# Kernel optimization log

Hardware: AMD Instinct MI355X
Metric: run time of the kernel (lower is better)

## Reference

```python
"""Two layers of a hybrid decoder trunk (parallel GLA / chunked gMLP / sliding-window sink attention
branches merged by learned sigmoid gates, then a SwiGLU FFN; adaLN conditioning; ALiBi) run for
two request groups that share the same weights.

Inputs:
  x_prompt (BATCH, SEQ, D_MODEL), x_sample (DEC_BATCH, DEC_SEQ, D_MODEL)
  c_prompt (BATCH, D_MODEL), c_sample (DEC_BATCH, D_MODEL)
  state_gla   (DEPTH, DEC_BATCH, GLA_HEADS, GLA_DK, GLA_DV)   recurrent GLA matrix state
  cache_swa_k (DEPTH, DEC_BATCH, min(WINDOW, PAST_LEN), SWA_HKV, SWA_HD)  last window K rows
  cache_swa_v (DEPTH, DEC_BATCH, min(WINDOW, PAST_LEN), SWA_HKV, SWA_HD)  last window V rows
  weights with a leading DEPTH axis.
Output tuple:
  y_prompt            (BATCH, SEQ, D_MODEL)
  y_sample            (DEC_BATCH, DEC_SEQ, D_MODEL)
  state_gla_prompt    (DEPTH, BATCH, GLA_HEADS, GLA_DK, GLA_DV)      final GLA state after the prompt
  state_gla_sample    (DEPTH, DEC_BATCH, GLA_HEADS, GLA_DK, GLA_DV)  updated GLA state
  cache_swa_k_prompt  (DEPTH, BATCH, min(WINDOW, SEQ), SWA_HKV, SWA_HD)  last window K rows of the prompt
  cache_swa_v_prompt  (DEPTH, BATCH, min(WINDOW, SEQ), SWA_HKV, SWA_HD)
  cache_swa_k_sample  (DEPTH, DEC_BATCH, DEC_SEQ, SWA_HKV, SWA_HD)   new K rows (to append to window buffer)
  cache_swa_v_sample  (DEPTH, DEC_BATCH, DEC_SEQ, SWA_HKV, SWA_HD)
  state_gmlp_v_sample (DEPTH, DEC_BATCH, DEC_SEQ, GM_WIDTH)         normalised v rows of the open gMLP chunk
"""
import jax, jax.numpy as jnp
from jax import lax
import numpy as np

D_MODEL = 2048
BATCH = 2
SEQ = 4096
DEPTH = 2
DEC_BATCH = 128
DEC_SEQ = 1
PAST_LEN = 8192

GLA_HEADS = 4
GLA_DK = 256
GLA_DV = 512
GLA_KEY = GLA_HEADS * GLA_DK
GLA_VAL = GLA_HEADS * GLA_DV
GLA_RANK = 16
GLA_GATE_NORM = 16.0
GLA_CHUNK = 16
GM_WIDTH = 1024
GM_GROUPS = 4
GM_GW = GM_WIDTH // GM_GROUPS
GM_CHUNK = 128
SWA_HQ = 16
SWA_HKV = 4
SWA_G = SWA_HQ // SWA_HKV
SWA_HD = 64
WINDOW = 128
FFN_HIDDEN = ((8 * D_MODEL // 3 + 255) // 256) * 256
N_BRANCH = 3
IN_WIDTHS = (GLA_KEY, GLA_KEY, GLA_VAL, GLA_VAL, GLA_RANK,
             GM_WIDTH, GM_WIDTH,
             SWA_HQ * SWA_HD, SWA_HKV * SWA_HD, SWA_HKV * SWA_HD,
             N_BRANCH * D_MODEL)
IN_WIDTH = sum(IN_WIDTHS)
EPS = 1e-6
NEG_BIG = -1e30


def _split_points():
    return [int(v) for v in np.cumsum(np.array(IN_WIDTHS))[:-1]]


def _rmsnorm(x, w):
    xf = x.astype(jnp.float32)
    y = xf * lax.rsqrt(jnp.mean(xf * xf, axis=-1, keepdims=True) + EPS)
    return (y * w.astype(jnp.float32)).astype(x.dtype)


def _layernorm(x, w, b):
    xf = x.astype(jnp.float32)
    mu = jnp.mean(xf, axis=-1, keepdims=True)
    var = jnp.mean(jnp.square(xf - mu), axis=-1, keepdims=True)
    y = (xf - mu) * lax.rsqrt(var + EPS)
    return (y * w.astype(jnp.float32) + b.astype(jnp.float32)).astype(x.dtype)


def _alibi_slopes():
    return jnp.exp2(-8.0 * jnp.arange(1, SWA_HQ + 1, dtype=jnp.float32) / SWA_HQ)


def _gla_chunked(q, k, v, gk, s0):
    """Exact per-token GLA recurrence S_t = diag(exp(gk_t)) S_{t-1} + k_t v_t^T, o_t = q_t S_t,
    evaluated in blocks of GLA_CHUNK positions. q,k,gk (B,T,H,DK), v (B,T,H,DV), s0 (B,H,DK,DV)."""
    B, T, H, _ = q.shape
    C = min(GLA_CHUNK, T)
    N = T // C

    def blocks(a):
        return a.astype(jnp.float32).reshape(B, N, C, H, a.shape[-1]).transpose(1, 0, 3, 2, 4)

    causal = jnp.tril(jnp.ones((C, C), dtype=bool))

    def step(S, inp):
        qc, kc, vc, gc = inp
        b = jnp.cumsum(gc, axis=-2)
        bl = b[:, :, -1:, :]
        q_in = qc * jnp.exp(b)
        a = jnp.einsum('bhtd,bhsd->bhts', q_in, kc * jnp.exp(-b))
        a = jnp.where(causal, a, 0.0)
        o = jnp.einsum('bhts,bhsv->bhtv', a, vc) + jnp.einsum('bhtd,bhdv->bhtv', q_in, S)
        S = jnp.exp(bl[:, :, 0, :])[..., None] * S + jnp.einsum('bhsd,bhsv->bhdv', kc * jnp.exp(bl - b), vc)
        return S, o

    S, o = lax.scan(step, s0.astype(jnp.float32), (blocks(q), blocks(k), blocks(v), blocks(gk)))
    o = o.transpose(1, 0, 3, 2, 4).reshape(B, T, H, GLA_DV)
    return o.astype(v.dtype), S


def _gla_recurrent(q, k, v, gk, s0):
    """Per-token GLA recurrence starting from carried state s0 (B,H,DK,DV)."""
    def step(S, inp):
        qt, kt, vt, gt = inp
        S = jnp.exp(gt)[..., None] * S + kt[..., None] * vt[..., None, :]
        return S, jnp.einsum('bhd,bhdv->bhv', qt, S)

    xs = tuple(a.astype(jnp.float32).transpose(1, 0, 2, 3) for a in (q, k, v, gk))
    S, o = lax.scan(step, s0.astype(jnp.float32), xs)
    return o.transpose(1, 0, 2, 3).astype(v.dtype), S


def _spatial_gate(u, v, ws, bs, nw, nb):
    """gMLP spatial gating over 128-position chunks: gelu(u) * (W_s LN(gelu(v)) + b), W_s causal per group.
    u, v (B,T,GM_WIDTH); ws (GM_GROUPS,GM_CHUNK,GM_CHUNK); bs (GM_GROUPS,GM_CHUNK)."""
    B, T, _ = u.shape
    C = min(GM_CHUNK, T)
    N = T // C
    u = jax.nn.gelu(u)
    v = _layernorm(jax.nn.gelu(v), nw, nb)
    vb = v.reshape(B, N, C, GM_GROUPS, GM_GW)
    w_m = jnp.where(jnp.tril(jnp.ones((C, C), dtype=bool)), ws[:, :C, :C], 0.0)
    mixed = jnp.einsum('gts,bnsgc->bntgc', w_m, vb) + bs[:, :C].T[None, None, :, :, None]
    return u * mixed.reshape(B, T, GM_WIDTH), v


def _sink_attention(q, k, v, dist, valid, sinks):
    """Softmax attention with ALiBi and a learned per-head sink logit.
    q (B,N,Q,HKV,G,HD); k,v (B,N,K,HKV,HD); dist, valid (N or 1, Q, K); sinks (HQ,)."""
    slopes = _alibi_slopes().reshape(SWA_HKV, SWA_G)[None, None, :, :, None, None]
    s = jnp.einsum('bnqkgd,bnskd->bnkgqs', q, k).astype(jnp.float32) * (SWA_HD ** -0.5)
    s = s - slopes * dist.astype(jnp.float32)[None, :, None, None]
    s = jnp.where(valid[None, :, None, None], s, NEG_BIG)
    sink = sinks.astype(jnp.float32).reshape(SWA_HKV, SWA_G)[None, None, :, :, None, None]
    m = jnp.maximum(jnp.max(s, axis=-1, keepdims=True), sink)
    p = jnp.exp(s - m)
    probs = p / (jnp.sum(p, axis=-1, keepdims=True) + jnp.exp(sink - m))
    return jnp.einsum('bnkgqs,bnskd->bnqkgd', probs.astype(v.dtype), v)


def _swa_prompt(q, k, v, sinks):
    """Banded blocks of WINDOW queries; each block reads the previous and its own key block."""
    B, T = q.shape[:2]
    W = WINDOW
    N = T // W
    qb = q.reshape(B, N, W, SWA_HKV, SWA_G, SWA_HD)
    kb = k.reshape(B, N, W, SWA_HKV, SWA_HD)
    vb = v.reshape(B, N, W, SWA_HKV, SWA_HD)
    kcat = jnp.concatenate([jnp.concatenate([jnp.zeros_like(kb[:, :1]), kb[:, :-1]], axis=1), kb], axis=2)
    vcat = jnp.concatenate([jnp.concatenate([jnp.zeros_like(vb[:, :1]), vb[:, :-1]], axis=1), vb], axis=2)
    i = jnp.arange(W)[:, None]
    j = jnp.arange(2 * W)[None, :]
    dist = (W + i - j)[None]
    keypos = jnp.arange(N)[:, None, None] * W - W + j[None]
    valid = (dist >= 0) & (dist < WINDOW) & (keypos >= 0)
    o = _sink_attention(qb, kcat, vcat, dist, valid, sinks)
    return o.reshape(B, T, SWA_HQ * SWA_HD)


def _swa_sample(q, k, v, kbuf, vbuf, sinks):
    """New tokens at positions PAST_LEN.. read the window buffer plus themselves."""
    B, S = q.shape[:2]
    Wb = kbuf.shape[1]
    kcat = jnp.concatenate([kbuf.astype(k.dtype), k], axis=1)[:, None]
    vcat = jnp.concatenate([vbuf.astype(v.dtype), v], axis=1)[:, None]
    qb = q.reshape(B, 1, S, SWA_HKV, SWA_G, SWA_HD)
    dist = (jnp.arange(S)[:, None] + Wb - jnp.arange(Wb + S)[None, :])[None]
    valid = (dist >= 0) & (dist < WINDOW)
    o = _sink_attention(qb, kcat, vcat, dist, valid, sinks)
    return o.reshape(B, S, SWA_HQ * SWA_HD)


def _mixer_block(h, p, gla_s0, kbuf, vbuf):
    B, T, _ = h.shape
    z = h @ p['w_in']
    qa, ka, va, ga, lra, ub, vb, qc, kc, vc, gates = jnp.split(z, _split_points(), axis=-1)
    gk = jax.nn.log_sigmoid(lra @ p['w_gk2'] + p['b_gk']) / GLA_GATE_NORM
    qa = qa.reshape(B, T, GLA_HEADS, GLA_DK) * (GLA_DK ** -0.5)
    ka = ka.reshape(B, T, GLA_HEADS, GLA_DK)
    va = va.reshape(B, T, GLA_HEADS, GLA_DV)
    gk = gk.reshape(B, T, GLA_HEADS, GLA_DK)
    if gla_s0 is None:
        s0 = jnp.zeros((B, GLA_HEADS, GLA_DK, GLA_DV), jnp.float32)
        oa, s_new = _gla_chunked(qa, ka, va, gk, s0)
    else:
        oa, s_new = _gla_recurrent(qa, ka, va, gk, gla_s0)
    oa = _rmsnorm(oa, p['gla_norm_w']) * jax.nn.silu(ga.reshape(B, T, GLA_HEADS, GLA_DV))
    oa = oa.reshape(B, T, GLA_VAL)
    ob, v_gm = _spatial_gate(ub, vb, p['gm_ws'], p['gm_bs'], p['gm_norm_w'], p['gm_norm_b'])
    qc = qc.reshape(B, T, SWA_HQ, SWA_HD)
    kc = kc.reshape(B, T, SWA_HKV, SWA_HD)
    vc = vc.reshape(B, T, SWA_HKV, SWA_HD)
    if kbuf is None:
        oc = _swa_prompt(qc, kc, vc, p['swa_sinks'])
        keep = min(WINDOW, T)
        k_rows, v_rows = kc[:, T - keep:], vc[:, T - keep:]
    else:
        oc = _swa_sample(qc, kc, vc, kbuf, vbuf, p['swa_sinks'])
        k_rows, v_rows = kc, vc
    g_a, g_b, g_c = jnp.split(jax.nn.sigmoid(gates), N_BRANCH, axis=-1)
    merged = g_a * (oa @ p['w_pa']) + g_b * (ob @ p['w_pb']) + g_c * (oc @ p['w_pc'])
    return merged @ p['w_o'], s_new, k_rows, v_rows, v_gm


def _layer(x, c, p, gla_s0, kbuf, vbuf):
    mod = (jax.nn.silu(c) @ p['w_ada'] + p['b_ada'])[:, None, :]
    sh1, sc1, g1, sh2, sc2, g2 = jnp.split(mod, 6, axis=-1)
    h = _rmsnorm(x, p['norm1_w']) * (1.0 + sc1) + sh1
    mix, s_new, k_rows, v_rows, v_gm = _mixer_block(h, p, gla_s0, kbuf, vbuf)
    x = x + g1 * mix
    h2 = _rmsnorm(x, p['norm2_w']) * (1.0 + sc2) + sh2
    a, b = jnp.split(h2 @ p['w_ffn_in'], 2, axis=-1)
    x = x + g2 * ((jax.nn.silu(a) * b) @ p['w_ffn_out'])
    return x, s_new, k_rows, v_rows, v_gm


def setup_inputs(seed: int = 0) -> dict:
    key = jax.random.key(seed)
    ks = jax.random.split(key, 32)

    def nrm(k, shape, scale):
        return jax.random.normal(k, shape, jnp.float32) * scale

    D = D_MODEL
    wb = min(WINDOW, PAST_LEN)
    return {
        'x_prompt': nrm(ks[0], (BATCH, SEQ, D), 1.0),
        'x_sample': nrm(ks[1], (DEC_BATCH, DEC_SEQ, D), 1.0),
        'c_prompt': nrm(ks[2], (BATCH, D), 1.0),
        'c_sample': nrm(ks[3], (DEC_BATCH, D), 1.0),
        'state_gla': nrm(ks[4], (DEPTH, DEC_BATCH, GLA_HEADS, GLA_DK, GLA_DV), 0.5),
        'cache_swa_k': nrm(ks[5], (DEPTH, DEC_BATCH, wb, SWA_HKV, SWA_HD), 1.0),
        'cache_swa_v': nrm(ks[6], (DEPTH, DEC_BATCH, wb, SWA_HKV, SWA_HD), 1.0),
        'w_ada': nrm(ks[7], (DEPTH, D, 6 * D), 0.5 * D ** -0.5),
        'b_ada': nrm(ks[8], (DEPTH, 6 * D), 0.01),
        'norm1_w': 1.0 + nrm(ks[9], (DEPTH, D), 0.02),
        'norm2_w': 1.0 + nrm(ks[10], (DEPTH, D), 0.02),
        'w_in': nrm(ks[11], (DEPTH, D, IN_WIDTH), D ** -0.5),
        'w_gk2': nrm(ks[12], (DEPTH, GLA_RANK, GLA_KEY), GLA_RANK ** -0.5),
        'b_gk': nrm(ks[13], (DEPTH, GLA_KEY), 0.01),
        'gla_norm_w': 1.0 + nrm(ks[14], (DEPTH, GLA_DV), 0.02),
        'gm_norm_w': 1.0 + nrm(ks[15], (DEPTH, GM_WIDTH), 0.02),
        'gm_norm_b': nrm(ks[16], (DEPTH, GM_WIDTH), 0.01),
        'gm_ws': nrm(ks[17], (DEPTH, GM_GROUPS, GM_CHUNK, GM_CHUNK), 0.5 * GM_CHUNK ** -0.5),
        'gm_bs': 1.0 + nrm(ks[18], (DEPTH, GM_GROUPS, GM_CHUNK), 0.02),
        'swa_sinks': nrm(ks[19], (DEPTH, SWA_HQ), 1.0),
        'w_pa': nrm(ks[20], (DEPTH, GLA_VAL, D), GLA_VAL ** -0.5),
        'w_pb': nrm(ks[21], (DEPTH, GM_WIDTH, D), GM_WIDTH ** -0.5),
        'w_pc': nrm(ks[22], (DEPTH, SWA_HQ * SWA_HD, D), (SWA_HQ * SWA_HD) ** -0.5),
        'w_o': nrm(ks[23], (DEPTH, D, D), D ** -0.5),
        'w_ffn_in': nrm(ks[24], (DEPTH, D, 2 * FFN_HIDDEN), D ** -0.5),
        'w_ffn_out': nrm(ks[25], (DEPTH, FFN_HIDDEN, D), FFN_HIDDEN ** -0.5),
        'final_norm_w': 1.0 + nrm(ks[26], (D,), 0.02),
    }


def reference(x_prompt, x_sample, c_prompt, c_sample, state_gla, cache_swa_k, cache_swa_v,
              w_ada, b_ada, norm1_w, norm2_w, w_in, w_gk2, b_gk, gla_norm_w, gm_norm_w, gm_norm_b,
              gm_ws, gm_bs, swa_sinks, w_pa, w_pb, w_pc, w_o, w_ffn_in, w_ffn_out, final_norm_w):
    xp, xs = x_prompt, x_sample
    gla_p, gla_s, kp, vp, ksm, vsm, gmv_s = [], [], [], [], [], [], []
    for l in range(DEPTH):
        p = {'w_ada': w_ada[l], 'b_ada': b_ada[l], 'norm1_w': norm1_w[l], 'norm2_w': norm2_w[l],
             'w_in': w_in[l], 'w_gk2': w_gk2[l], 'b_gk': b_gk[l], 'gla_norm_w': gla_norm_w[l],
             'gm_norm_w': gm_norm_w[l], 'gm_norm_b': gm_norm_b[l], 'gm_ws': gm_ws[l], 'gm_bs': gm_bs[l],
             'swa_sinks': swa_sinks[l], 'w_pa': w_pa[l], 'w_pb': w_pb[l], 'w_pc': w_pc[l], 'w_o': w_o[l],
             'w_ffn_in': w_ffn_in[l], 'w_ffn_out': w_ffn_out[l]}
        xp, s_p, k_p, v_p, _ = _layer(xp, c_prompt, p, None, None, None)
        xs, s_s, k_s, v_s, gv_s = _layer(xs, c_sample, p, state_gla[l], cache_swa_k[l], cache_swa_v[l])
        gla_p.append(s_p)
        gla_s.append(s_s)
        kp.append(k_p)
        vp.append(v_p)
        ksm.append(k_s)
        vsm.append(v_s)
        gmv_s.append(gv_s)
    y_prompt = _rmsnorm(xp, final_norm_w)
    y_sample = _rmsnorm(xs, final_norm_w)
    state_gla_prompt = jnp.stack(gla_p, axis=0)
    state_gla_sample = jnp.stack(gla_s, axis=0)
    cache_swa_k_prompt = jnp.stack(kp, axis=0)
    cache_swa_v_prompt = jnp.stack(vp, axis=0)
    cache_swa_k_sample = jnp.stack(ksm, axis=0)
    cache_swa_v_sample = jnp.stack(vsm, axis=0)
    state_gmlp_v_sample = jnp.stack(gmv_s, axis=0)
    return (y_prompt, y_sample, state_gla_prompt, state_gla_sample, cache_swa_k_prompt, cache_swa_v_prompt,
            cache_swa_k_sample, cache_swa_v_sample, state_gmlp_v_sample)
```

## Files before the change

### kernel.hip

```cpp
#include <hip/hip_runtime.h>
#include <cstdio>
#include <cstdint>
namespace pg8 {
#define PG8_LAS __attribute__((address_space(3)))
typedef unsigned short bf16_t;
typedef short bf16x8 __attribute__((ext_vector_type(8)));
typedef float f32x4 __attribute__((ext_vector_type(4)));
typedef unsigned u32x4 __attribute__((ext_vector_type(4)));
constexpr int BM = 256, BK = 64, HALF = 128, HTB = HALF * BK * 2  , STAGE_BYTES = 8 * HTB, NXCD = 8, WGM = 8;

__host__ __device__ __forceinline__ int lds_byte(int r, int c) { const int st = (r >> 4) * 2 + (c >> 5), rr = r & 15, cc = c & 31, ob = rr * 64 + cc * 2; return st * 1024 + (ob ^ (((ob >> 9) & 1) << 5)); }
__host__ __device__ __forceinline__ void stage_rc(int b, int& R, int& C) { const int st = b / 1024, sb = b % 1024, swz = sb ^ (((sb >> 9) & 1) << 5); R = (st >> 1) * 16 + swz / 64; C = (st & 1) * 32 + (swz % 64) / 2; }
__host__ __device__ __forceinline__ int perm32(int rho) { const int n = rho >> 4, i = rho & 15; return 8 * (i >> 2) + 4 * n + (i & 3); }

struct Unit { int pm, pn, kt0, nt; };
struct Gemm { const bf16_t* A; const bf16_t* Bt; int M, N, K, ld; };

struct StaticOrder {
    int nM, nN, nwg, G, c, ntf;
    __host__ __device__ __forceinline__ void init(int M, int N, int G_, int c_, int K) { nM = M / BM; nN = N / BM; nwg = nM * nN; G = G_; c = c_; ntf = K / BK; }
    __host__ __device__ __forceinline__ bool next(int i, Unit& u) const {
        const long L = (long)i * G + c; if (L >= nwg) return false;
        int wgid = (int)L; { const int q = nwg / NXCD, r = nwg % NXCD, xcd = wgid % NXCD, off = wgid / NXCD; wgid = (xcd < r ? xcd * (q + 1) : r * (q + 1) + (xcd - r) * q) + off; }
        const int nig = WGM * nN, gid = wgid / nig, fm = gid * WGM, gsz = (nM - fm) < WGM ? (nM - fm) : WGM;
        u.pm = fm + ((wgid % nig) % gsz); u.pn = (wgid % nig) / gsz; u.kt0 = 0; u.nt = ntf; return true;
    }
    __device__ __forceinline__ void a_ready(const Unit&) const {}
    __device__ __forceinline__ void done(const Unit&) const {}
};
struct MiniOrder {
    StaticOrder main; int nmini, ntm;
    __host__ __device__ __forceinline__ void init(int G_, int c_, int K, int ntm_, int var = 0) { main.init(32 * BM, 2048, G_, c_, K); ntm = ntm_; nmini = (var & 4) ? 0 : 8 * ((K / BK) / ntm_); }
    __host__ __device__ __forceinline__ bool next(int i, Unit& u) const {
        const bool has_mini = main.c < nmini;
        if (has_mini && i == 0) { const int m = main.c; u.pm = 32; u.pn = m & 7; u.kt0 = ntm * (m >> 3); u.nt = ntm; return true; }
        return main.next(has_mini ? i - 1 : i, u);
    }
    __device__ __forceinline__ void a_ready(const Unit&) const {}
    __device__ __forceinline__ void done(const Unit&) const {}
};


typedef __bf16 bf16x2_t __attribute__((ext_vector_type(2)));
__device__ __forceinline__ unsigned cvt_pk_bf16(float lo, float hi) { bf16x2_t v; v[0] = (__bf16)lo; v[1] = (__bf16)hi; return __builtin_bit_cast(unsigned, v); }
typedef float f32x2 __attribute__((ext_vector_type(2)));
__device__ __forceinline__ f32x2 gelu_pk(f32x2 v) {
    const f32x2 av = __builtin_elementwise_abs(v), d = av * 0.2316418882f + 1.0f;
    f32x2 t; t.x = __builtin_amdgcn_rcpf(d.x); t.y = __builtin_amdgcn_rcpf(d.y);
    f32x2 q = t * 0.5307027145f + (-0.7265760135f); q = q * t + 0.7107068705f; q = q * t + (-0.142248368f); q = q * t + 0.127414796f; q = q * t;
    const f32x2 s = (v * v) * (-0.72134752044f);
    f32x2 e; e.x = __builtin_amdgcn_exp2f(s.x); e.y = __builtin_amdgcn_exp2f(s.y);
    const f32x2 m = v * (q * e), r = v - m;
    f32x2 o; o.x = v.x < 0.f ? m.x : r.x; o.y = v.y < 0.f ? m.y : r.y; return o;
}

template <int ACT  > struct EpiBf16 {
    static constexpr bool PERM = true, AFTER_DRAIN = false, HAS_HOOK = false; static_assert(ACT == 0 || ACT == 1, "EpiBf16: ACT is 0 (none) or 1 (gelu_pk)");
    bf16_t* O; int ldc; const float* bias; int split_cols; size_t split_stride; float scale0;
    __device__ __forceinline__ void operator()(const f32x4 (&acc)[2][2][4][2], const Unit& u, int wr, int wc, int fr, int fq) const {
        const int row0 = u.pm * BM + wr * 64 + fr; int colt = u.pn * BM; bf16_t* base = O;
        float sc = 1.f; if (split_cols) { const int t = colt / split_cols; base += (size_t)t * split_stride; colt -= t * split_cols; if (t == 0) sc = scale0; }
        const int col0 = colt + wc * 32 + 8 * fq, bcol0 = u.pn * BM + wc * 32 + 8 * fq;
        f32x4 bv[2][2];
#pragma unroll
        for (int bj = 0; bj < 2; ++bj)
#pragma unroll
            for (int n = 0; n < 2; ++n) bv[bj][n] = bias ? *(const f32x4*)(bias + bcol0 + bj * HALF + 4 * n) : (f32x4){0.f, 0.f, 0.f, 0.f};
#pragma unroll
        for (int ai = 0; ai < 2; ++ai)
#pragma unroll
            for (int m = 0; m < 4; ++m) { bf16_t* rowp = base + (size_t)(row0 + ai * HALF + m * 16) * ldc + col0;
#pragma unroll
                for (int bj = 0; bj < 2; ++bj) { f32x4 v0 = acc[ai][bj][m][0] + bv[bj][0], v1 = acc[ai][bj][m][1] + bv[bj][1];
                    if (ACT == 1) { f32x2 a = gelu_pk((f32x2){v0[0], v0[1]}), b = gelu_pk((f32x2){v0[2], v0[3]}), c = gelu_pk((f32x2){v1[0], v1[1]}), d = gelu_pk((f32x2){v1[2], v1[3]});
                        v0 = (f32x4){a.x, a.y, b.x, b.y}; v1 = (f32x4){c.x, c.y, d.x, d.y}; }
                    v0 = v0 * sc; v1 = v1 * sc; u32x4 w; w.x = cvt_pk_bf16(v0[0], v0[1]); w.y = cvt_pk_bf16(v0[2], v0[3]); w.z = cvt_pk_bf16(v1[0], v1[1]); w.w = cvt_pk_bf16(v1[2], v1[3]);
                    *(u32x4*)(rowp + bj * HALF) = w; } }
    }
};
struct EpiF32 {
    static constexpr bool PERM = false, AFTER_DRAIN = false, HAS_HOOK = false;
    float* C; int ldc; const float* bias;
    __device__ __forceinline__ void operator()(const f32x4 (&acc)[2][2][4][2], const Unit& u, int wr, int wc, int fr, int fq) const {
        const int row0 = u.pm * BM + wr * 64 + fr, col0 = u.pn * BM + wc * 32 + 4 * fq;
        f32x4 bv[2][2];
#pragma unroll
        for (int bj = 0; bj < 2; ++bj)
#pragma unroll
            for (int n = 0; n < 2; ++n) bv[bj][n] = bias ? *(const f32x4*)(bias + col0 + bj * HALF + n * 16) : (f32x4){0.f, 0.f, 0.f, 0.f};
#pragma unroll
        for (int ai = 0; ai < 2; ++ai)
#pragma unroll
            for (int m = 0; m < 4; ++m) { float* rowp = C + (size_t)(row0 + ai * HALF + m * 16) * ldc + col0;
#pragma unroll
                for (int bj = 0; bj < 2; ++bj)
#pragma unroll
                    for (int n = 0; n < 2; ++n) *(f32x4*)(rowp + bj * HALF + n * 16) = acc[ai][bj][m][n] + bv[bj][n]; }
    }
};
__device__ __forceinline__ float bf_lo(unsigned w) { return __uint_as_float(w << 16); }
__device__ __forceinline__ float bf_hi(unsigned w) { return __uint_as_float(w & 0xffff0000u); }
__device__ __forceinline__ float fsigmoid(float x) { return __builtin_amdgcn_rcpf(1.0f + __expf(-x)); }
__device__ __forceinline__ float fsilu(float x) { return x * fsigmoid(x); }
__device__ __forceinline__ int batch_of_row(int row) { return row < 4096 ? 0 : (row < 8192 ? 1 : (row - 8192 < 128 ? row - 8190 : 129)); }
typedef unsigned u32x2 __attribute__((ext_vector_type(2)));

struct EpiZ {
    static constexpr bool PERM = true, AFTER_DRAIN = false, HAS_HOOK = false;
    bf16_t* O; int ldc; int gate_pn0; int var;
    __device__ __forceinline__ void operator()(const f32x4 (&acc)[2][2][4][2], const Unit& u, int wr, int wc, int fr, int fq) const {
        if (var & 1) return;
        const int row0 = u.pm * BM + wr * 64 + fr, col0 = u.pn * BM + wc * 32 + 8 * fq; const bool gt = (u.pn >= gate_pn0) && !(var & 2);
#pragma unroll
        for (int ai = 0; ai < 2; ++ai)
#pragma unroll
            for (int m = 0; m < 4; ++m) { bf16_t* rowp = O + (size_t)(row0 + ai * HALF + m * 16) * ldc + col0;
#pragma unroll
                for (int bj = 0; bj < 2; ++bj) { f32x4 v0 = acc[ai][bj][m][0], v1 = acc[ai][bj][m][1];
                    if (gt) {
#pragma unroll
                        for (int j = 0; j < 4; ++j) { v0[j] = 1.0f + __expf(-fminf(fmaxf(v0[j], -40.f), 40.f)); v1[j] = 1.0f + __expf(-fminf(fmaxf(v1[j], -40.f), 40.f)); } }
                    u32x4 w; w.x = cvt_pk_bf16(v0[0], v0[1]); w.y = cvt_pk_bf16(v0[2], v0[3]); w.z = cvt_pk_bf16(v1[0], v1[1]); w.w = cvt_pk_bf16(v1[2], v1[3]);
                    *(u32x4*)(rowp + bj * HALF) = w; } }
    }
};
struct EpiProjR {
    static constexpr bool PERM = true, AFTER_DRAIN = false, HAS_HOOK = true;
    const bf16_t* Z; int ldz; int gcol0; float* PART; bf16_t* MG; int mp0; int var;
    __device__ __forceinline__ bool hook_at(const Unit& u, int t) const { return u.nt == 64 && (t == 32 || t == 48) && !(var & 2); }
    __device__ __forceinline__ void hook(f32x4 (&acc)[2][2][4][2], const Unit& u, int t, int wr, int wc, int fr, int fq) const {
        int row0 = u.pm * BM + wr * 64 + fr, col0 = u.pn * BM + wc * 32 + 8 * fq; asm volatile("" : "+v"(row0), "+v"(col0));
        const int gp = gcol0 + (t == 32 ? 0 : 2048);
#pragma unroll
        for (int ai = 0; ai < 2; ++ai) {
            u32x4 gprev[4][2], gnext[4][2];
#pragma unroll
            for (int m = 0; m < 4; ++m) { const bf16_t* zp = Z + (size_t)(row0 + ai * HALF + m * 16) * ldz + gp + col0;
#pragma unroll
                for (int bj = 0; bj < 2; ++bj) { gprev[m][bj] = *(const u32x4*)(zp + bj * HALF); gnext[m][bj] = *(const u32x4*)(zp + 2048 + bj * HALF); } }
#pragma unroll
            for (int m = 0; m < 4; ++m)
#pragma unroll
                for (int bj = 0; bj < 2; ++bj) { const u32x4 gpv = gprev[m][bj], gnx = gnext[m][bj];
                    f32x4 r0, r1; r0[0] = bf_lo(gnx.x) * __builtin_amdgcn_rcpf(bf_lo(gpv.x)); r0[1] = bf_hi(gnx.x) * __builtin_amdgcn_rcpf(bf_hi(gpv.x));
                    r0[2] = bf_lo(gnx.y) * __builtin_amdgcn_rcpf(bf_lo(gpv.y)); r0[3] = bf_hi(gnx.y) * __builtin_amdgcn_rcpf(bf_hi(gpv.y));
                    r1[0] = bf_lo(gnx.z) * __builtin_amdgcn_rcpf(bf_lo(gpv.z)); r1[1] = bf_hi(gnx.z) * __builtin_amdgcn_rcpf(bf_hi(gpv.z));
                    r1[2] = bf_lo(gnx.w) * __builtin_amdgcn_rcpf(bf_lo(gpv.w)); r1[3] = bf_hi(gnx.w) * __builtin_amdgcn_rcpf(bf_hi(gpv.w));
                    acc[ai][bj][m][0] = acc[ai][bj][m][0] * r0; acc[ai][bj][m][1] = acc[ai][bj][m][1] * r1; }
            asm volatile("" ::: "memory"); }
        asm volatile("s_waitcnt vmcnt(0)" ::: "memory");
    }
    __device__ __forceinline__ void operator()(const f32x4 (&acc)[2][2][4][2], const Unit& u, int wr, int wc, int fr, int fq) const {
        if (var & 1) return;
        int row0 = u.pm * BM + wr * 64 + fr, col0 = u.pn * BM + wc * 32 + 8 * fq; asm volatile("" : "+v"(row0), "+v"(col0));
        const bool mini = u.nt != 64; const int br = mini ? (u.kt0 < 32 ? 0 : (u.kt0 < 48 ? 1 : 2)) : 2;
#pragma unroll
        for (int ai = 0; ai < 2; ++ai) {
            u32x4 gw[4][2];
#pragma unroll
            for (int m = 0; m < 4; ++m) { const bf16_t* zp = Z + (size_t)(row0 + ai * HALF + m * 16) * ldz + gcol0 + br * 2048 + col0;
#pragma unroll
                for (int bj = 0; bj < 2; ++bj) gw[m][bj] = *(const u32x4*)(zp + bj * HALF); }
#pragma unroll
            for (int m = 0; m < 4; ++m) { const int row = row0 + ai * HALF + m * 16;
#pragma unroll
                for (int bj = 0; bj < 2; ++bj) { const int col = col0 + bj * HALF; const u32x4 gq = gw[m][bj];
                    f32x4 g0, g1; g0[0] = __builtin_amdgcn_rcpf(bf_lo(gq.x)); g0[1] = __builtin_amdgcn_rcpf(bf_hi(gq.x)); g0[2] = __builtin_amdgcn_rcpf(bf_lo(gq.y)); g0[3] = __builtin_amdgcn_rcpf(bf_hi(gq.y));
                    g1[0] = __builtin_amdgcn_rcpf(bf_lo(gq.z)); g1[1] = __builtin_amdgcn_rcpf(bf_hi(gq.z)); g1[2] = __builtin_amdgcn_rcpf(bf_lo(gq.w)); g1[3] = __builtin_amdgcn_rcpf(bf_hi(gq.w));
                    const f32x4 v0 = acc[ai][bj][m][0] * g0, v1 = acc[ai][bj][m][1] * g1;
                    if (!mini) { u32x4 w; w.x = cvt_pk_bf16(v0[0], v0[1]); w.y = cvt_pk_bf16(v0[2], v0[3]); w.z = cvt_pk_bf16(v1[0], v1[1]); w.w = cvt_pk_bf16(v1[2], v1[3]); *(u32x4*)(MG + (size_t)row * 2048 + col) = w; }
                    else if (ai == 0) { float* pp = PART + ((size_t)(u.kt0 / u.nt) * 128 + (row - mp0)) * 2048 + col; *(f32x4*)pp = v0; *(f32x4*)(pp + 4) = v1; } } }
            asm volatile("" ::: "memory"); }
    }
};
struct EpiResid {
    static constexpr bool PERM = false, AFTER_DRAIN = false, HAS_HOOK = false;
    float* X; const float* Xin; const float* gate; int ldg; float* PART; int mp0; int var;
    __device__ __forceinline__ void operator()(const f32x4 (&acc)[2][2][4][2], const Unit& u, int wr, int wc, int fr, int fq) const {
        if (var & 1) return;
        int row0 = u.pm * BM + wr * 64 + fr, col0 = u.pn * BM + wc * 32 + 4 * fq; asm volatile("" : "+v"(row0), "+v"(col0)); const bool mini = u.pm >= 32;
#pragma unroll
        for (int ai = 0; ai < 2; ++ai)
#pragma unroll
            for (int mp = 0; mp < 2; ++mp) {
                f32x4 gg[2][4], xx[2][4];
#pragma unroll
                for (int mm = 0; mm < 2; ++mm) { const int row = row0 + ai * HALF + (2 * mp + mm) * 16; const float* gp = gate + (size_t)batch_of_row(row) * ldg + col0; const float* xp = Xin + (size_t)row * 2048 + col0;
#pragma unroll
                    for (int q = 0; q < 4; ++q) { gg[mm][q] = *(const f32x4*)(gp + (q >> 1) * HALF + (q & 1) * 16); if (!mini) xx[mm][q] = *(const f32x4*)(xp + (q >> 1) * HALF + (q & 1) * 16); } }
#pragma unroll
                for (int mm = 0; mm < 2; ++mm) { const int m = 2 * mp + mm, row = row0 + ai * HALF + m * 16; float* xp = X + (size_t)row * 2048 + col0;
#pragma unroll
                    for (int q = 0; q < 4; ++q) { float* xq = xp + (q >> 1) * HALF + (q & 1) * 16; const f32x4 v = gg[mm][q] * acc[ai][q >> 1][m][q & 1];
                        if (!mini) *(f32x4*)xq = xx[mm][q] + v;
                        else if (ai == 0) *(f32x4*)(PART + ((size_t)(u.kt0 / u.nt) * 128 + (row - mp0)) * 2048 + col0 + (q >> 1) * HALF + (q & 1) * 16) = v; } }
                asm volatile("" ::: "memory"); }
    }
};
struct EpiSwiGLU {
    static constexpr bool PERM = true, AFTER_DRAIN = false, HAS_HOOK = false;
    bf16_t* ACT; int ldc;
    __device__ __forceinline__ void operator()(const f32x4 (&acc)[2][2][4][2], const Unit& u, int wr, int wc, int fr, int fq) const {
        const int row0 = u.pm * BM + wr * 64 + fr, col0 = u.pn * HALF + wc * 32 + 8 * fq;
#pragma unroll
        for (int ai = 0; ai < 2; ++ai)
#pragma unroll
            for (int m = 0; m < 4; ++m) { bf16_t* rowp = ACT + (size_t)(row0 + ai * HALF + m * 16) * ldc + col0;
                const f32x4 a0 = acc[ai][0][m][0], a1 = acc[ai][0][m][1], b0 = acc[ai][1][m][0], b1 = acc[ai][1][m][1];
                u32x4 w; w.x = cvt_pk_bf16(fsilu(a0[0]) * b0[0], fsilu(a0[1]) * b0[1]); w.y = cvt_pk_bf16(fsilu(a0[2]) * b0[2], fsilu(a0[3]) * b0[3]);
                w.z = cvt_pk_bf16(fsilu(a1[0]) * b1[0], fsilu(a1[1]) * b1[1]); w.w = cvt_pk_bf16(fsilu(a1[2]) * b1[2], fsilu(a1[3]) * b1[3]);
                *(u32x4*)rowp = w; }
    }
};
template <class Epi, class Sched, bool ALIGN_EPI = false, bool SP2 = false>
__device__ __forceinline__ void gemm_phase(PG8_LAS unsigned char* lds, const Gemm g, const Sched& S, const Epi& E) {
    int tid_ = threadIdx.x; asm volatile("" : "+v"(tid_));
    const int tid = tid_, wid = __builtin_amdgcn_readfirstlane(tid >> 6), lane = tid & 63, wr = wid >> 2, wc = wid & 3, fr = lane & 15, fq = lane >> 4;
    const int LD = g.ld;
    unsigned voffA[2], voffB[2];
#pragma unroll
    for (int i = 0; i < 2; ++i) { int R, C; stage_rc(tid * 16 + i * 8192, R, C); const int Rb = Epi::PERM ? ((R & ~31) + perm32(R & 31)) : R;
        voffA[i] = (unsigned)(R * LD + C) * 2u; voffB[i] = (unsigned)(Rb * LD + C) * 2u; }
    const size_t kstep = (size_t)(BK * 2);
    const size_t hstep = (size_t)HALF * LD * 2;
    const size_t tstep = 2 * hstep;
    const unsigned ldsw = (unsigned)wid * 1024u;
    const int aoff = lds_byte(wr * 64 + fr, fq * 8), boff = lds_byte(wc * 32 + fr, fq * 8);
#define PG8_SA(b, h) (((b) * 2 + (h)) * HTB)
#define PG8_SB(b, h) ((4 + (b) * 2 + (h)) * HTB)
#define PG8_STAGE(bufoff, gbase, voff) do { _Pragma("unroll") for (int _i = 0; _i < 2; ++_i) \
        __builtin_amdgcn_global_load_lds((const unsigned*)((const char*)(gbase) + (voff)[_i]), (PG8_LAS unsigned*)(lds + (bufoff) + ldsw + _i * 8192), 16, 0, 0); } while (0)
#define PG8_LDA(dst, b, h) do { _Pragma("unroll") for (int m = 0; m < 4; ++m) _Pragma("unroll") for (int k = 0; k < 2; ++k) dst[m][k] = *(const PG8_LAS bf16x8*)(lds + PG8_SA(b, h) + aoff + m * 2048 + k * 1024); } while (0)
#define PG8_LDB(dst, b, h) do { _Pragma("unroll") for (int n = 0; n < 2; ++n) _Pragma("unroll") for (int k = 0; k < 2; ++k) dst[n][k] = *(const PG8_LAS bf16x8*)(lds + PG8_SB(b, h) + boff + n * 2048 + k * 1024); } while (0)
#define PG8_MMA(ai, bj, At, Bt) do { __builtin_amdgcn_s_setprio(1); _Pragma("unroll") for (int m = 0; m < 4; ++m) _Pragma("unroll") for (int n = 0; n < 2; ++n) _Pragma("unroll") for (int k = 0; k < 2; ++k) \
        acc[ai][bj][m][n] = __builtin_amdgcn_mfma_f32_16x16x32_bf16(Bt[n][k], At[m][k], acc[ai][bj][m][n], 0, 0, 0); __builtin_amdgcn_s_setprio(0); } while (0)
#define PG8_WAIT_V(n) asm volatile("s_waitcnt vmcnt(" #n ")" ::: "memory")
#define PG8_WAIT_L(n) asm volatile("s_waitcnt lgkmcnt(" #n ")" ::: "memory")
#define PG8_BAR __builtin_amdgcn_s_barrier()
#define PG8_SCHED __builtin_amdgcn_sched_barrier(0)
    Unit cur, nxt; int ui = 0;
    if (!S.next(0, cur)) return;
    f32x4 acc[2][2][4][2];
#pragma unroll
    for (int a = 0; a < 2; ++a)
#pragma unroll
        for (int b = 0; b < 2; ++b)
#pragma unroll
            for (int m = 0; m < 4; ++m)
#pragma unroll
                for (int n = 0; n < 2; ++n) acc[a][b][m][n] = (f32x4){0.f, 0.f, 0.f, 0.f};
    bf16x8 At[4][2], B0[2][2], B1[2][2];
    const char* cA = (const char*)g.A + (size_t)cur.pm * tstep + (size_t)cur.kt0 * kstep; const char* cB = (const char*)g.Bt + (size_t)cur.pn * tstep + (size_t)cur.kt0 * kstep;
    S.a_ready(cur);
    if constexpr (SP2) {
        PG8_STAGE(PG8_SB(0, 0), cB, voffB); PG8_STAGE(PG8_SB(0, 1), cB + hstep, voffB); PG8_STAGE(PG8_SA(0, 0), cA, voffA); PG8_STAGE(PG8_SA(0, 1), cA + hstep, voffA);
        if (wr == 1) PG8_BAR;
        PG8_WAIT_V(2); PG8_BAR;
        PG8_STAGE(PG8_SB(1, 0), cB + kstep, voffB); PG8_STAGE(PG8_SA(1, 0), cA + kstep, voffA); PG8_STAGE(PG8_SB(1, 1), cB + hstep + kstep, voffB);
        PG8_WAIT_V(6); PG8_BAR;
    } else {
        PG8_STAGE(PG8_SB(0, 0), cB, voffB); PG8_STAGE(PG8_SA(0, 0), cA, voffA); PG8_STAGE(PG8_SB(0, 1), cB + hstep, voffB); PG8_STAGE(PG8_SA(0, 1), cA + hstep, voffA);
        if (wr == 1) PG8_BAR;
        PG8_WAIT_V(4); PG8_BAR;
        PG8_STAGE(PG8_SB(1, 0), cB + kstep, voffB); PG8_STAGE(PG8_SA(1, 0), cA + kstep, voffA); PG8_STAGE(PG8_SB(1, 1), cB + hstep + kstep, voffB);
        PG8_WAIT_V(6); PG8_BAR;
    }
    for (;;) {
        const bool has_next = S.next(ui + 1, nxt);
        const char* nA = has_next ? (const char*)g.A + (size_t)nxt.pm * tstep + (size_t)nxt.kt0 * kstep : cA; const char* nB = has_next ? (const char*)g.Bt + (size_t)nxt.pn * tstep + (size_t)nxt.kt0 * kstep : cB;
        const int nt = cur.nt;
        for (int t = 0; t < nt; t += 2) {
            const bool last = (t == nt - 2);
            if constexpr (Epi::HAS_HOOK) { if (E.hook_at(cur, t)) E.hook(acc, cur, t, wr, wc, fr, fq); }
            const char* a1 = cA + (size_t)(t + 1) * kstep;
            const char* a2 = last ? nA : cA + (size_t)(t + 2) * kstep; const char* b2 = last ? nB : cB + (size_t)(t + 2) * kstep;
            const char* a3 = a2 + kstep; const char* b3 = b2 + kstep;
            if (last && has_next) S.a_ready(nxt);
            if constexpr (SP2) {
            PG8_LDB(B0, 0, 0); PG8_LDB(B1, 0, 1); PG8_SCHED; PG8_LDA(At, 0, 0); PG8_STAGE(PG8_SA(1, 1), a1 + hstep, voffA);
            PG8_WAIT_V(8); PG8_WAIT_L(0); PG8_BAR; PG8_MMA(0, 0, At, B0); PG8_MMA(0, 1, At, B1); PG8_BAR; PG8_SCHED;
            PG8_LDA(At, 0, 1); PG8_STAGE(PG8_SB(0, 0), b2, voffB); PG8_STAGE(PG8_SB(0, 1), b2 + hstep, voffB); PG8_STAGE(PG8_SA(0, 0), a2, voffA);
            PG8_WAIT_V(8); PG8_WAIT_L(0); PG8_BAR; PG8_MMA(1, 0, At, B0); PG8_MMA(1, 1, At, B1); PG8_BAR; PG8_SCHED;
            PG8_LDB(B0, 1, 0); PG8_LDB(B1, 1, 1); PG8_SCHED; PG8_LDA(At, 1, 0); PG8_STAGE(PG8_SA(0, 1), a2 + hstep, voffA);
            PG8_WAIT_V(8); PG8_WAIT_L(0); PG8_BAR; PG8_MMA(0, 0, At, B0); PG8_MMA(0, 1, At, B1); PG8_BAR; PG8_SCHED;
            PG8_LDA(At, 1, 1); PG8_STAGE(PG8_SB(1, 0), b3, voffB); PG8_STAGE(PG8_SB(1, 1), b3 + hstep, voffB); PG8_STAGE(PG8_SA(1, 0), a3, voffA);
            PG8_WAIT_V(8); PG8_WAIT_L(0); PG8_BAR; PG8_MMA(1, 0, At, B0); PG8_MMA(1, 1, At, B1); PG8_BAR; PG8_SCHED;
            } else {
            PG8_LDB(B0, 0, 0); PG8_SCHED; PG8_LDA(At, 0, 0); PG8_STAGE(PG8_SA(1, 1), a1 + hstep, voffA);
            PG8_WAIT_L(8); PG8_BAR; PG8_WAIT_L(0); PG8_MMA(0, 0, At, B0); PG8_BAR; PG8_SCHED;
            PG8_LDB(B1, 0, 1); PG8_STAGE(PG8_SB(0, 0), b2, voffB);
            PG8_BAR; PG8_WAIT_L(0); PG8_MMA(0, 1, At, B1); PG8_BAR;
            PG8_LDA(At, 0, 1); PG8_STAGE(PG8_SA(0, 0), a2, voffA);
            PG8_BAR; PG8_WAIT_L(0); PG8_MMA(1, 0, At, B0); PG8_BAR; PG8_SCHED;
            PG8_STAGE(PG8_SB(0, 1), b2 + hstep, voffB);
            PG8_WAIT_V(6); PG8_BAR; PG8_MMA(1, 1, At, B1); PG8_BAR;
            PG8_LDB(B0, 1, 0); PG8_SCHED; PG8_LDA(At, 1, 0); PG8_STAGE(PG8_SA(0, 1), a2 + hstep, voffA);
            PG8_WAIT_L(8); PG8_BAR; PG8_WAIT_L(0); PG8_MMA(0, 0, At, B0); PG8_BAR; PG8_SCHED;
            PG8_LDB(B1, 1, 1); PG8_STAGE(PG8_SB(1, 0), b3, voffB);
            PG8_BAR; PG8_WAIT_L(0); PG8_MMA(0, 1, At, B1); PG8_BAR;
            PG8_LDA(At, 1, 1); PG8_STAGE(PG8_SA(1, 0), a3, voffA);
            PG8_BAR; PG8_WAIT_L(0); PG8_MMA(1, 0, At, B0); PG8_BAR; PG8_SCHED;
            PG8_STAGE(PG8_SB(1, 1), b3 + hstep, voffB);
            PG8_WAIT_V(6); PG8_BAR; PG8_MMA(1, 1, At, B1); PG8_BAR;
            }
        }
        if constexpr (ALIGN_EPI) { if (wr == 0) PG8_BAR; }
        if constexpr (!Epi::AFTER_DRAIN) { E(acc, cur, wr, wc, fr, fq); S.done(cur); }
        if (!has_next) break;
#pragma unroll
        for (int a = 0; a < 2; ++a)
#pragma unroll
            for (int b = 0; b < 2; ++b)
#pragma unroll
                for (int m = 0; m < 4; ++m)
#pragma unroll
                    for (int n = 0; n < 2; ++n) acc[a][b][m][n] = (f32x4){0.f, 0.f, 0.f, 0.f};
        cur = nxt; cA = nA; cB = nB; ++ui;
        if constexpr (ALIGN_EPI) { if (wr == 1) PG8_BAR; }
    }
    PG8_WAIT_V(0);
    if constexpr (!ALIGN_EPI) { if (wr == 0) PG8_BAR; }
    PG8_BAR;
    if constexpr (Epi::AFTER_DRAIN) { E.fused(acc, cur, wr, wc, fr, fq, lds, wid, lane); S.done(cur); }
#undef PG8_SA
#undef PG8_SB
#undef PG8_STAGE
#undef PG8_LDA
#undef PG8_LDB
#undef PG8_MMA
#undef PG8_WAIT_V
#undef PG8_WAIT_L
#undef PG8_BAR
#undef PG8_SCHED
}
}
constexpr int NWAVES = 8, NT = NWAVES * 64;
constexpr int D = 2048, MP = 8192, MS = 128, MR = MP + MS, MT = 8448;
constexpr int SEQ = 4096;
constexpr int NZ = 15872;
constexpr int NZW = 16128;
constexpr int ZQA = 0, ZKA = 1024, ZVA = 2048, ZGA = 4096, ZUB = 6144, ZVB = 7168, ZQC = 8192, ZKC = 9216, ZVC = 9472, ZGT = 9728, ZLR = 15872;
constexpr int NIN = 15888, FF = 5632, NADA = 12288;
constexpr int MOD_SH1 = 0, MOD_SC1 = 2048, MOD_G1 = 4096, MOD_SH2 = 6144, MOD_SC2 = 8192, MOD_G2 = 10240;
constexpr float EPS = 1e-6f;
constexpr size_t O_YP = 0, O_YS = 16777216, O_SGP = 17039360, O_SGS = 19136512, O_CKP = 153354240, O_CVP = 153485312, O_CKS = 153616384, O_CVS = 153681920, O_GMV = 153747456, O_END = 154009600;
enum { I_XP = 0, I_XS, I_CP, I_CS, I_SGLA, I_CK, I_CV, I_WADA, I_BADA, I_N1W, I_N2W, I_WIN, I_WGK2, I_BGK, I_GLANW, I_GMNW, I_GMNB, I_GMWS, I_GMBS, I_SINK, I_WPA, I_WPB, I_WPC, I_WO, I_WFI, I_WFO, I_FNW, N_IN };

constexpr size_t MiB = 1u << 20;
constexpr size_t WS_CTL = 0, CTL_ZERO_BYTES = 1 * MiB;
constexpr size_t WS_WADA = 2 * MiB;
constexpr size_t WS_CA   = WS_WADA + 2 * 48 * MiB;
constexpr size_t WS_MOD  = WS_CA + 1 * MiB;
constexpr size_t WS_WIN  = WS_MOD + 24 * MiB;
constexpr size_t WS_WPRJ = WS_WIN + 2 * 63 * MiB;
constexpr size_t WS_WO   = WS_WPRJ + 32 * MiB;
constexpr size_t WS_WFI  = WS_WO + 16 * MiB;
constexpr size_t WS_WFO  = WS_WFI + 88 * MiB;
constexpr size_t WS_X    = WS_WFO + 44 * MiB;
constexpr size_t WS_H    = WS_X + 66 * MiB;
constexpr size_t WS_Z    = WS_H + 33 * MiB;
constexpr size_t WS_OABC = WS_Z + 260 * MiB;
constexpr size_t WS_M32  = WS_OABC + 66 * MiB;
constexpr size_t WS_MG   = WS_M32 + 66 * MiB;
constexpr size_t WS_ACT  = WS_MG + 33 * MiB;
constexpr size_t WS_GK   = WS_ACT + 91 * MiB;
constexpr size_t WS_OB   = WS_GK + 33 * MiB;
constexpr size_t WS_VN   = WS_OB + 65 * MiB;
constexpr size_t WS_QT   = WS_VN + 33 * MiB;
constexpr size_t WS_KH   = WS_QT + 16 * MiB;
constexpr size_t WS_AI   = WS_KH + 16 * MiB;
constexpr size_t WS_GAM  = WS_AI + 4 * MiB;
constexpr size_t WS_GST  = WS_GAM + 1 * MiB;
constexpr size_t WS_GAMS = WS_GST + 32 * MiB;
constexpr size_t WS_VNB  = WS_GAMS + 1 * MiB;
constexpr size_t WS_PART = WS_VNB + 16 * MiB;
constexpr size_t WS_END  = WS_PART + 32 * MiB;
static_assert((size_t)MT * NZ * 2 <= 260 * MiB && (size_t)MT * FF * 2 <= 91 * MiB && (size_t)NZW * D * 2 <= 63 * MiB, "ws map");
constexpr int CW_BAR = 4096;

constexpr int RING_BYTES = 131072;
constexpr int MISC_OFF = 150 * 1024;
constexpr int LDS_BYTES = 152 * 1024;

#define GAS __attribute__((address_space(1)))
#define LAS __attribute__((address_space(3)))
typedef unsigned short bf16;
typedef unsigned v4u __attribute__((ext_vector_type(4)));
typedef unsigned v2u __attribute__((ext_vector_type(2)));
typedef float f32x4 __attribute__((ext_vector_type(4)));
#define LDS_WAIT() asm volatile("s_waitcnt lgkmcnt(0)" ::: "memory")
#define VM_WAIT() asm volatile("s_waitcnt vmcnt(0)" ::: "memory")
typedef __bf16 bf16x2_t __attribute__((ext_vector_type(2)));
__device__ __forceinline__ unsigned pk2(float lo, float hi) { bf16x2_t v; v[0] = (__bf16)lo; v[1] = (__bf16)hi; return __builtin_bit_cast(unsigned, v); }
__device__ __forceinline__ unsigned f2bf(float f) { return pk2(f, 0.f) & 0xffffu; }
__device__ __forceinline__ float bf2f(bf16 b) { return __uint_as_float(((unsigned)b) << 16); }
__device__ __forceinline__ float wave_sum(float v) {
#pragma unroll
    for (int o = 1; o < 64; o <<= 1) v += __shfl_xor(v, o);
    return v;
}
__device__ __forceinline__ float sigmoidf_(float x) { return 1.0f / (1.0f + __expf(-x)); }
__device__ __forceinline__ float siluf_(float x) { return x * sigmoidf_(x); }
__device__ __forceinline__ float geluf_(float x) { return x * sigmoidf_(1.5957691216057308f * (x + 0.044715f * x * x * x)); }
__device__ __forceinline__ float logsigmoidf_(float x) { return fminf(x, 0.f) - log1pf(expf(-fabsf(x))); }
#define XB_TMO      128
#define XB_XCNT(j)  (256  + 64 * (j))
#define XB_XSUB(j)  (1280 + 64 * (j))
#define XB_XGEN(j)  (2304 + 64 * (j))
#define XB_TOP      3328
#define XB_TOPGEN   3392
#define XCD_BAR_WORDS 3456
#define XB_SPIN_CAP (1u << 18)

__device__ __forceinline__ unsigned xb_ld(unsigned* p)              { return __hip_atomic_load(p, __ATOMIC_RELAXED, __HIP_MEMORY_SCOPE_AGENT); }
__device__ __forceinline__ unsigned xb_add(unsigned* p, unsigned v) { return __hip_atomic_fetch_add(p, v, __ATOMIC_RELAXED, __HIP_MEMORY_SCOPE_AGENT); }
__device__ __forceinline__ unsigned xb_xcc_id() { return (unsigned)__builtin_amdgcn_s_getreg((3 << 11) | 20) & 0xFu; }
#define XB_SPIN(cond, bar) do { unsigned _sp = 0; while (cond) { __builtin_amdgcn_s_sleep(1); \
    if ((++_sp & 255u) == 0u) { if (xb_ld(&(bar)[XB_TMO])) break; if (_sp > XB_SPIN_CAP) { atomicAdd(&(bar)[XB_TMO], 1u); break; } } } } while (0)

struct XcdBarrier {
    unsigned* bar; unsigned x;
    volatile LAS unsigned* st;
};

__device__ __forceinline__ XcdBarrier xcd_barrier_post(unsigned* bar, volatile LAS unsigned* st) {
    XcdBarrier b; b.bar = bar; b.x = xb_xcc_id(); b.st = st;
    if (threadIdx.x == 0) (void)xb_add(&bar[XB_XCNT(b.x)], 1u);
    return b;
}
__device__ __forceinline__ void xcd_barrier_complete(unsigned* bar, unsigned x, unsigned& nloc, unsigned& nx) {
    const unsigned G = gridDim.x * gridDim.y * gridDim.z;
    unsigned sum, cnt, mine, sp = 0u;
    for (;;) {
        sum = 0u; cnt = 0u; mine = 0u;
#pragma unroll
        for (unsigned j = 0; j < 16; ++j) { const unsigned c = xb_ld(&bar[XB_XCNT(j)]); sum += c; cnt += (c > 0u) ? 1u : 0u; mine = (j == x) ? c : mine; }
        if (sum == G) break;
        __builtin_amdgcn_s_sleep(1);
        if ((++sp & 255u) == 0u) { if (xb_ld(&bar[XB_TMO])) break; if (sp > XB_SPIN_CAP) { atomicAdd(&bar[XB_TMO], 1u); break; } }
    }
    nloc = mine > 0u ? mine : 1u; nx = cnt > 0u ? cnt : 1u;
}

__device__ __forceinline__ void xcd_barrier(const XcdBarrier& b) {
    asm volatile("s_waitcnt vmcnt(0)" ::: "memory");
    __syncthreads();
    if (threadIdx.x == 0) {
        unsigned* bar = b.bar;
        __builtin_amdgcn_s_waitcnt(0);
        unsigned nloc = b.st[0], nx = b.st[1];
        if (nloc == 0u) { xcd_barrier_complete(bar, b.x, nloc, nx); b.st[0] = nloc; b.st[1] = nx; }
        const unsigned old = xb_add(&bar[XB_XSUB(b.x)], 1u);
        const unsigned gen = old / nloc;
        if (old + 1u == (gen + 1u) * nloc) {
            __builtin_amdgcn_fence(__ATOMIC_RELEASE, "agent");
            asm volatile("s_waitcnt vmcnt(0)" ::: "memory");
            const unsigned og = xb_add(&bar[XB_TOP], 1u);
            const unsigned tg = og / nx;
            if (og + 1u == (tg + 1u) * nx) xb_add(&bar[XB_TOPGEN], 1u);
            else XB_SPIN(xb_ld(&bar[XB_TOPGEN]) == tg, bar);
            __builtin_amdgcn_fence(__ATOMIC_ACQUIRE, "agent");
            xb_add(&bar[XB_XGEN(b.x)], 1u);
            asm volatile("s_waitcnt vmcnt(0)" ::: "memory");
        } else {
            XB_SPIN(xb_ld(&bar[XB_XGEN(b.x)]) == gen, bar);
            __builtin_amdgcn_fence(__ATOMIC_ACQUIRE, "agent");
            asm volatile("s_waitcnt vmcnt(0)" ::: "memory");
        }
    }
    __syncthreads();
}
struct Prm { const float* in[N_IN]; float* out; unsigned char* ws; int ph_lo, ph_hi, var, pad; };
static_assert(sizeof(Prm) == N_IN * 8 + 32, "Prm has no padding bytes");
struct Frame {
    LAS unsigned char* lds;
    int vcu, G;
};
struct Tix { int tid, lane, wave; };
__device__ __forceinline__ Tix tix() { int t = threadIdx.x; asm volatile("" : "+v"(t)); Tix r; r.tid = t; r.lane = t & 63; r.wave = __builtin_amdgcn_readfirstlane(t >> 6); return r; }

__device__ __forceinline__ int map_col(int mode, int n) {
    if (mode == 1) return n < 6144 ? n : (n < 6160 ? ZLR + (n - 6144) : n - 16);
    if (mode == 2) return n < FF ? ((n >> 7) * 256 + (n & 127)) : ((((n - FF) >> 7) * 256) + 128 + ((n - FF) & 127));
    return n;
}
__device__ __forceinline__ void conv_item(const float* W, int K, int N, bf16* WT, int ld, int koff, int mode, LAS float* scr, int item, int lane) {
    const int nkb = K / 64, nb = item / nkb, kb = item % nkb, k0 = 64 * kb, n0 = 64 * nb;
    const int q = lane & 15, kr = lane >> 4; const bool okc = (n0 + 4 * q) < N;
    f32x4 v[16];
#pragma unroll
    for (int i = 0; i < 16; ++i) v[i] = okc ? *(const f32x4*)(W + (size_t)(k0 + 4 * i + kr) * N + n0 + 4 * q) : (f32x4){0.f, 0.f, 0.f, 0.f};
#pragma unroll
    for (int i = 0; i < 16; ++i) { LAS float* s = scr + (4 * i + kr) * 65 + 4 * q; s[0] = v[i].x; s[1] = v[i].y; s[2] = v[i].z; s[3] = v[i].w; }
    LDS_WAIT(); asm volatile("" ::: "memory");
    const int c = lane & 7;
#pragma unroll
    for (int j = 0; j < 8; ++j) { const int n = (lane >> 3) + 8 * j; const LAS float* s = scr + (8 * c) * 65 + n;
        v4u o; o.x = pk2(s[0 * 65], s[1 * 65]); o.y = pk2(s[2 * 65], s[3 * 65]); o.z = pk2(s[4 * 65], s[5 * 65]); o.w = pk2(s[6 * 65], s[7 * 65]);
        if (n0 + n < N) *(GAS v4u*)(WT + (size_t)map_col(mode, n0 + n) * ld + koff + k0 + 8 * c) = o; }
    LDS_WAIT(); asm volatile("" ::: "memory");
}
struct ConvDesc { const float* W; bf16* WT; int K, N, ld, koff, mode, items; };

__device__ __forceinline__ void phase_convert(Frame& F) {
    const Tix T = tix();
    const __attribute__((address_space(4))) Prm* Pk = (const __attribute__((address_space(4))) Prm*)__builtin_amdgcn_kernarg_segment_ptr(); asm volatile("" : "+s"(Pk));
    LAS float* scr = (LAS float*)(F.lds + T.wave * 16640);
    const int gw = F.vcu * NWAVES + T.wave, NGW = F.G * NWAVES;
    unsigned char* ws = Pk->ws;
    for (int l = 0; l < 2; ++l) {
        for (int mi = 1; mi < 8; ++mi) {
            ConvDesc d;
            if (mi == 0)      { d.W = Pk->in[I_WADA] + (size_t)l * D * NADA; d.WT = (bf16*)(ws + WS_WADA) + (size_t)l * NADA * D; d.K = D; d.N = NADA; d.ld = D; d.koff = 0; d.mode = 0; }
            else if (mi == 1) { d.W = Pk->in[I_WIN] + (size_t)l * D * NIN;   d.WT = (bf16*)(ws + WS_WIN) + (size_t)l * NZW * D;    d.K = D; d.N = NIN;  d.ld = D; d.koff = 0; d.mode = 1; }
            else if (mi == 2) { d.W = Pk->in[I_WPA] + (size_t)l * 2048 * D;  d.WT = (bf16*)(ws + WS_WPRJ) + (size_t)l * D * 4096; d.K = 2048; d.N = D; d.ld = 4096; d.koff = 0; d.mode = 0; }
            else if (mi == 3) { d.W = Pk->in[I_WPB] + (size_t)l * 1024 * D;  d.WT = (bf16*)(ws + WS_WPRJ) + (size_t)l * D * 4096; d.K = 1024; d.N = D; d.ld = 4096; d.koff = 2048; d.mode = 0; }
            else if (mi == 4) { d.W = Pk->in[I_WPC] + (size_t)l * 1024 * D;  d.WT = (bf16*)(ws + WS_WPRJ) + (size_t)l * D * 4096; d.K = 1024; d.N = D; d.ld = 4096; d.koff = 3072; d.mode = 0; }
            else if (mi == 5) { d.W = Pk->in[I_WO] + (size_t)l * D * D;      d.WT = (bf16*)(ws + WS_WO) + (size_t)l * D * D;      d.K = D; d.N = D; d.ld = D; d.koff = 0; d.mode = 0; }
            else if (mi == 6) { d.W = Pk->in[I_WFI] + (size_t)l * D * 2 * FF; d.WT = (bf16*)(ws + WS_WFI) + (size_t)l * 2 * FF * D; d.K = D; d.N = 2 * FF; d.ld = D; d.koff = 0; d.mode = 2; }
            else              { d.W = Pk->in[I_WFO] + (size_t)l * FF * D;    d.WT = (bf16*)(ws + WS_WFO) + (size_t)l * D * FF;    d.K = FF; d.N = D; d.ld = FF; d.koff = 0; d.mode = 0; }
            d.items = (d.K / 64) * ((d.N + 63) / 64);
            for (int it = gw; it < d.items; it += NGW) conv_item(d.W, d.K, d.N, d.WT, d.ld, d.koff, d.mode, scr, it, T.lane);
        }
    }
    { bf16* CA = (bf16*)(ws + WS_CA);
      for (int i = blockIdx.x * NT + T.tid; i < 256 * D; i += F.G * NT) { const int r = i >> 11, c = i & 2047; float v = 0.f;
          if (r < 2) v = Pk->in[I_CP][r * D + c]; else if (r < 130) v = Pk->in[I_CS][(r - 2) * D + c];
          CA[i] = (bf16)f2bf(r < 130 ? siluf_(v) : 0.f); } }
    { f32x4* X4 = (f32x4*)(ws + WS_X); const f32x4* xp = (const f32x4*)Pk->in[I_XP]; const f32x4* xs = (const f32x4*)Pk->in[I_XS];
      (void)xp;
      for (int i = MP * D / 4 + blockIdx.x * NT + T.tid; i < MT * D / 4; i += F.G * NT) { const int r = i >> 9;
          X4[i] = r < MR ? xs[i - MP * D / 4] : (f32x4){0.f, 0.f, 0.f, 0.f}; } }
}

template <bool FINAL>
__device__ __forceinline__ void phase_norm_t(Frame& F, float* X, const float* nw, const float* mod, int sh_off, int sc_off, bf16* H, float* out, const float* part, int nsl, const float* Xp = nullptr  ) {
    const Tix T = tix();
    const int gw = F.vcu * NWAVES + T.wave, NGW = F.G * NWAVES;
    const int nit = FINAL ? MP : MP + (MT - MR);
    f32x4 vn[8];
    const float* Xs = Xp ? Xp : X;
    if (gw < nit) { const int row = gw < MP ? gw : gw + MS; const f32x4* xr = (const f32x4*)((row < MP ? Xs : X) + (size_t)row * D) + T.lane;
#pragma unroll
        for (int j = 0; j < 8; ++j) vn[j] = xr[64 * j]; }
    for (int it = gw; it < nit; it += NGW) {
        const int row = it < MP ? it : it + MS;
        f32x4 v[8]; float s = 0.f;
#pragma unroll
        for (int j = 0; j < 8; ++j) v[j] = vn[j];
        if (it + NGW < nit) { const int it2 = it + NGW, row2 = it2 < MP ? it2 : it2 + MS; const f32x4* xr = (const f32x4*)((row2 < MP ? Xs : X) + (size_t)row2 * D) + T.lane;
#pragma unroll
            for (int j = 0; j < 8; ++j) vn[j] = xr[64 * j]; }
#pragma unroll
        for (int j = 0; j < 8; ++j) s += (v[j].x * v[j].x + v[j].y * v[j].y) + (v[j].z * v[j].z + v[j].w * v[j].w);
        const float rstd = 1.0f / sqrtf(wave_sum(s) * (1.0f / D) + EPS);
        if (FINAL) { f32x4* o = (f32x4*)(out + (size_t)row * D) + T.lane;
#pragma unroll
            for (int j = 0; j < 8; ++j) { const f32x4 w = *(const f32x4*)(nw + 4 * (T.lane + 64 * j)); o[64 * j] = (v[j] * rstd) * w; } }
        else { const float* md = mod + (size_t)pg8::batch_of_row(row) * NADA; v2u* o = (v2u*)(H + (size_t)row * D) + T.lane;
#pragma unroll
            for (int j = 0; j < 8; ++j) { const int c = 4 * (T.lane + 64 * j);
                const f32x4 w = *(const f32x4*)(nw + c), sc = *(const f32x4*)(md + sc_off + c), sh = *(const f32x4*)(md + sh_off + c);
                const f32x4 y = (v[j] * rstd) * w * (sc + 1.0f) + sh;
                v2u q; q.x = pk2(y.x, y.y); q.y = pk2(y.z, y.w); o[64 * j] = q; } }
    }
    LAS float* red = (LAS float*)F.lds;
    for (int sr = (int)blockIdx.x; sr < MS; sr += F.G) {
        const int row = MP + sr, c = 4 * T.tid;
        f32x4 x = *(const f32x4*)(X + (size_t)row * D + c);
        { f32x4 pp[11];
#pragma unroll
          for (int s = 0; s < 11; ++s) pp[s] = s < nsl ? *(const f32x4*)(part + ((size_t)s * 128 + sr) * D + c) : (f32x4){0.f, 0.f, 0.f, 0.f};
#pragma unroll
          for (int s = 0; s < 11; ++s) x += pp[s]; }
        if (nsl > 0) *(f32x4*)(X + (size_t)row * D + c) = x;
        const float ss = wave_sum((x.x * x.x + x.y * x.y) + (x.z * x.z + x.w * x.w));
        __syncthreads();
        if (T.lane == 0) red[T.wave] = ss;
        __syncthreads();
        const float tot = ((red[0] + red[1]) + (red[2] + red[3])) + ((red[4] + red[5]) + (red[6] + red[7]));
        const float rstd = 1.0f / sqrtf(tot * (1.0f / D) + EPS);
        const f32x4 w = *(const f32x4*)(nw + c);
        if (FINAL) *(f32x4*)(out + (size_t)row * D + c) = (x * rstd) * w;
        else { const float* md = mod + (size_t)pg8::batch_of_row(row) * NADA; const f32x4 sc = *(const f32x4*)(md + sc_off + c), sh = *(const f32x4*)(md + sh_off + c);
            const f32x4 y = (x * rstd) * w * (sc + 1.0f) + sh; v2u q; q.x = pk2(y.x, y.y); q.y = pk2(y.z, y.w); *(v2u*)(H + (size_t)row * D + c) = q; }
    }
    __syncthreads();
}

__device__ __forceinline__ void gla_sample_unit(Frame& F, int unit, const bf16* Z, const bf16* H, const bf16* WlraT, const float* wgk2, const float* bgk, const float* Sin  , float* Sout, const float* gnw, bf16* OABC) {
    const Tix T = tix();
    const int b = unit >> 2, h = unit & 3; const size_t row = MP + b;
    LAS float* sq = (LAS float*)F.lds; LAS float* sk = sq + 256; LAS float* se = sk + 256; LAS float* red = se + 256;
    LAS float* lrs = red + 2048;
    __syncthreads();
    { const int rr = T.tid & 15, ksg = T.tid >> 4; float a = 0.f;
      const bf16* hp = H + row * D + 64 * ksg; const bf16* wp = WlraT + (size_t)rr * D + 64 * ksg;
#pragma unroll
      for (int i = 0; i < 8; ++i) { const v4u hv = *(const v4u*)(hp + 8 * i), wv = *(const v4u*)(wp + 8 * i);
          a += (__uint_as_float(hv.x << 16) * __uint_as_float(wv.x << 16) + __uint_as_float(hv.x & 0xffff0000u) * __uint_as_float(wv.x & 0xffff0000u)) + (__uint_as_float(hv.y << 16) * __uint_as_float(wv.y << 16) + __uint_as_float(hv.y & 0xffff0000u) * __uint_as_float(wv.y & 0xffff0000u))
             + (__uint_as_float(hv.z << 16) * __uint_as_float(wv.z << 16) + __uint_as_float(hv.z & 0xffff0000u) * __uint_as_float(wv.z & 0xffff0000u)) + (__uint_as_float(hv.w << 16) * __uint_as_float(wv.w << 16) + __uint_as_float(hv.w & 0xffff0000u) * __uint_as_float(wv.w & 0xffff0000u)); }
      lrs[ksg * 16 + rr] = a; }
    __syncthreads();
    if (T.tid < 16) { float a = 0.f;
#pragma unroll
        for (int s = 0; s < 32; ++s) a += lrs[s * 16 + T.tid];
        lrs[512 + T.tid] = a; }
    __syncthreads();
    if (T.tid < 256) { const int d = T.tid; sq[d] = bf2f(Z[row * NZ + ZQA + h * 256 + d]) * 0.0625f; sk[d] = bf2f(Z[row * NZ + ZKA + h * 256 + d]);
        float x = bgk[h * 256 + d];
#pragma unroll
        for (int rr = 0; rr < 16; ++rr) x += lrs[512 + rr] * wgk2[rr * 1024 + h * 256 + d];
        se[d] = __expf((fminf(x, 0.f) - __logf(1.0f + __expf(-fabsf(x)))) * (1.0f / 16.0f)); }
    __syncthreads();
    const int c4 = T.tid & 127, rg = T.tid >> 7;
    f32x4 v; { const bf16* vp = Z + row * NZ + ZVA + h * 512 + 4 * c4; v.x = bf2f(vp[0]); v.y = bf2f(vp[1]); v.z = bf2f(vp[2]); v.w = bf2f(vp[3]); }
    const size_t base = ((size_t)b * 4 + h) * 256 * 512;
    f32x4 o = (f32x4){0.f, 0.f, 0.f, 0.f};
    for (int it0 = 0; it0 < 64; it0 += 32) {
        f32x4 sv[32];
#pragma unroll
        for (int u = 0; u < 32; ++u) sv[u] = __builtin_nontemporal_load((const f32x4*)(Sin + base + (size_t)(rg + 4 * (it0 + u)) * 512 + 4 * c4));
#pragma unroll
        for (int u = 0; u < 32; ++u) { const int dk = rg + 4 * (it0 + u);
            const f32x4 sn = sv[u] * se[dk] + v * sk[dk];
            __builtin_nontemporal_store(sn, (f32x4*)(Sout + base + (size_t)dk * 512 + 4 * c4));
            o += sn * sq[dk]; } }
    *(LAS f32x4*)(red + rg * 512 + 4 * c4) = o;
    __syncthreads();
    { const int c = T.tid; const float t = (red[c] + red[512 + c]) + (red[1024 + c] + red[1536 + c]);
      const float ss = wave_sum(t * t);
      if (T.lane == 0) lrs[600 + T.wave] = ss;
      __syncthreads();
      const float tot = ((lrs[600] + lrs[601]) + (lrs[602] + lrs[603])) + ((lrs[604] + lrs[605]) + (lrs[606] + lrs[607]));
      const float rstd = 1.0f / sqrtf(tot * (1.0f / 512.0f) + EPS);
      OABC[row * 4096 + h * 512 + c] = (bf16)f2bf(t * rstd * gnw[c] * siluf_(bf2f(Z[row * NZ + ZGA + h * 512 + c]))); }
}

__device__ __forceinline__ void gm_ln_row(const Tix& T, int row, const v2u (&vw)[4], const bf16* Z, const float* nw, const float* nb, bf16* VNB, float* gmv_out  , const float* ws_, const float* bs, bf16* OABC) {
    float x[16]; float s = 0.f;
#pragma unroll
    for (int j = 0; j < 4; ++j) { const v2u w = vw[j];
        x[4 * j + 0] = geluf_(__uint_as_float(w.x << 16)); x[4 * j + 1] = geluf_(__uint_as_float(w.x & 0xffff0000u)); x[4 * j + 2] = geluf_(__uint_as_float(w.y << 16)); x[4 * j + 3] = geluf_(__uint_as_float(w.y & 0xffff0000u));
        s += (x[4 * j] + x[4 * j + 1]) + (x[4 * j + 2] + x[4 * j + 3]); }
    const float mu = wave_sum(s) * (1.0f / 1024.0f); float q = 0.f;
#pragma unroll
    for (int i = 0; i < 16; ++i) { x[i] -= mu; q += x[i] * x[i]; }
    const float rstd = 1.0f / sqrtf(wave_sum(q) * (1.0f / 1024.0f) + EPS);
#pragma unroll
    for (int j = 0; j < 4; ++j) { const int c = 4 * (T.lane + 64 * j); const f32x4 w = *(const f32x4*)(nw + c), bb = *(const f32x4*)(nb + c);
        f32x4 y; y.x = x[4 * j] * rstd * w.x + bb.x; y.y = x[4 * j + 1] * rstd * w.y + bb.y; y.z = x[4 * j + 2] * rstd * w.z + bb.z; y.w = x[4 * j + 3] * rstd * w.w + bb.w;
        if (row < MP) { v2u o; o.x = pk2(y.x, y.y); o.y = pk2(y.z, y.w); *(v2u*)(VNB + (size_t)row * 1024 + c) = o; }
        else { *(f32x4*)(gmv_out + (size_t)(row - MP) * 1024 + c) = y;
            const int g = c >> 8; const float w00 = ws_[(size_t)g * 128 * 128], b0 = bs[g * 128];
            const v2u uq = *(const v2u*)(Z + (size_t)row * NZ + ZUB + c);
            v2u o; o.x = pk2(geluf_(__uint_as_float(uq.x << 16)) * (w00 * y.x + b0), geluf_(__uint_as_float(uq.x & 0xffff0000u)) * (w00 * y.y + b0));
            o.y = pk2(geluf_(__uint_as_float(uq.y << 16)) * (w00 * y.z + b0), geluf_(__uint_as_float(uq.y & 0xffff0000u)) * (w00 * y.w + b0));
            *(v2u*)(OABC + (size_t)row * 4096 + 2048 + c) = o; } }
}
__device__ __forceinline__ void gm_ln_rows(Frame& F, int ow, int OW, const bf16* Z, const float* nw, const float* nb, bf16* VNB, float* gmv_out, const float* ws_, const float* bs, bf16* OABC) {
    const Tix T = tix();
    const int w0 = ow * NWAVES + T.wave, stride = OW * NWAVES;
    v2u nx[4];
    if (w0 < MR) {
#pragma unroll
        for (int j = 0; j < 4; ++j) nx[j] = *(const v2u*)(Z + (size_t)w0 * NZ + ZVB + 4 * (T.lane + 64 * j)); }
    for (int row = w0; row < MR; row += stride) {
        v2u cur[4];
#pragma unroll
        for (int j = 0; j < 4; ++j) cur[j] = nx[j];
        if (row + stride < MR) {
#pragma unroll
            for (int j = 0; j < 4; ++j) nx[j] = *(const v2u*)(Z + (size_t)(row + stride) * NZ + ZVB + 4 * (T.lane + 64 * j)); }
        gm_ln_row(T, row, cur, Z, nw, nb, VNB, gmv_out, ws_, bs, OABC);
    }
}

__device__ __forceinline__ void cache_outs(Frame& F, int wg, int nwg, int l, const bf16* Z, float* out) {
    const Tix T = tix();
    for (int idx = wg * NT + T.tid; idx < 2 * 128 * 512; idx += nwg * NT) {
        const int c = idx & 511, r = (idx >> 9) & 127, b = idx >> 16; const size_t row = (size_t)b * SEQ + (SEQ - 128) + r;
        const float v = bf2f(Z[row * NZ + ZKC + c]);
        if (c < 256) out[O_CKP + ((size_t)(l * 2 + b) * 128 + r) * 256 + c] = v; else out[O_CVP + ((size_t)(l * 2 + b) * 128 + r) * 256 + (c - 256)] = v;
    }
    for (int idx = wg * NT + T.tid; idx < 128 * 512; idx += nwg * NT) {
        const int c = idx & 511, b = idx >> 9; const float v = bf2f(Z[(size_t)(MP + b) * NZ + ZKC + c]);
        if (c < 256) out[O_CKS + (size_t)(l * 128 + b) * 256 + c] = v; else out[O_CVS + (size_t)(l * 128 + b) * 256 + (c - 256)] = v;
    }
}

__device__ __forceinline__ void gla_fin(Frame& F, const float* OBf, const bf16* Z, const float* gnw, bf16* OABC) {
    const Tix T = tix();
    const bf16* OB = (const bf16*)OBf;
    const int gw = F.vcu * NWAVES + T.wave, NGW = F.G * NWAVES;
    v2u on[8], gn[8];
#define FIN_LOAD(rw) do { const bf16* op_ = OB + (size_t)(rw) * 2048 + 4 * T.lane; const bf16* gp_ = Z + (size_t)(rw) * NZ + ZGA + 4 * T.lane; \
        _Pragma("unroll") for (int j = 0; j < 8; ++j) { on[j] = *(const v2u*)(op_ + 256 * j); gn[j] = *(const v2u*)(gp_ + 256 * j); } } while (0)
    if (gw < MP) FIN_LOAD(gw);
    for (int row = gw; row < MP; row += NGW) {
        f32x4 o[8]; v2u gq[8];
#pragma unroll
        for (int j = 0; j < 8; ++j) { o[j] = (f32x4){__uint_as_float(on[j].x << 16), __uint_as_float(on[j].x & 0xffff0000u), __uint_as_float(on[j].y << 16), __uint_as_float(on[j].y & 0xffff0000u)}; gq[j] = gn[j]; }
        if (row + NGW < MP) FIN_LOAD(row + NGW);
#pragma unroll
        for (int h = 0; h < 4; ++h) { const f32x4 a = o[2 * h], b = o[2 * h + 1];
            const float s = (a.x * a.x + a.y * a.y) + (a.z * a.z + a.w * a.w) + (b.x * b.x + b.y * b.y) + (b.z * b.z + b.w * b.w);
            const float rstd = 1.0f / sqrtf(wave_sum(s) * (1.0f / 512.0f) + EPS);
#pragma unroll
            for (int jj = 0; jj < 2; ++jj) { const int j = 2 * h + jj, c = 4 * T.lane + 256 * jj; const f32x4 ov = o[j]; const f32x4 w = *(const f32x4*)(gnw + c);
                const float g0 = siluf_(__uint_as_float(gq[j].x << 16)), g1 = siluf_(__uint_as_float(gq[j].x & 0xffff0000u)), g2 = siluf_(__uint_as_float(gq[j].y << 16)), g3 = siluf_(__uint_as_float(gq[j].y & 0xffff0000u));
                v2u r; r.x = pk2(ov.x * rstd * w.x * g0, ov.y * rstd * w.y * g1); r.y = pk2(ov.z * rstd * w.z * g2, ov.w * rstd * w.w * g3);
                *(v2u*)(OABC + (size_t)row * 4096 + h * 512 + c) = r; } }
    }
#undef FIN_LOAD
}
typedef short bf16x8 __attribute__((ext_vector_type(8)));
typedef unsigned short u16x4 __attribute__((ext_vector_type(4)));
__device__ __forceinline__ unsigned offb(unsigned row, unsigned ch) { return 256u * row + 16u * (ch ^ (((row & 3u) << 2) | ((row >> 2) & 3u))); }
__device__ __forceinline__ unsigned tr_addr16(unsigned lane, unsigned c, unsigned ks, unsigned t) {
    const unsigned g = lane >> 4, q = (lane & 15u) >> 2, p = lane & 3u; return offb(32u * ks + 8u * g + 4u * t + q, 2u * c + (p >> 1)) + 8u * (p & 1u); }
struct TrLane { unsigned L0, L1, X0, X1; };
__device__ __forceinline__ TrLane tr_lane(unsigned lane) {
    const unsigned g = lane >> 4, q = (lane & 15u) >> 2, p = lane & 3u; TrLane t;
    const unsigned m0 = (q << 2) | ((2u * g) & 3u), m1 = (q << 2) | ((2u * g + 1u) & 3u);
    t.L0 = 2048u * g + 256u * q + 8u * (p & 1u) + 16u * ((p >> 1) ^ (m0 & 1u)); t.L1 = 2048u * g + 1024u + 256u * q + 8u * (p & 1u) + 16u * ((p >> 1) ^ (m1 & 1u));
    t.X0 = (m0 >> 1) << 5; t.X1 = (m1 >> 1) << 5; return t;
}
__device__ __forceinline__ void tr_frag2(unsigned base, const TrLane& tl, unsigned c, bf16x8& f0, bf16x8& f1) {
    const unsigned a0 = base + tl.L0 + ((c << 5) ^ tl.X0), a1 = base + tl.L1 + ((c << 5) ^ tl.X1);
    u16x4 r0, r1, r2, r3;
    asm volatile("ds_read_b64_tr_b16 %0, %4\n\tds_read_b64_tr_b16 %1, %5\n\tds_read_b64_tr_b16 %2, %4 offset:8192\n\tds_read_b64_tr_b16 %3, %5 offset:8192\n\ts_waitcnt lgkmcnt(0)"
                 : "=&v"(r0), "=&v"(r1), "=&v"(r2), "=&v"(r3) : "v"(a0), "v"(a1) : "memory");
    f0 = (bf16x8){(short)r0[0], (short)r0[1], (short)r0[2], (short)r0[3], (short)r1[0], (short)r1[1], (short)r1[2], (short)r1[3]};
    f1 = (bf16x8){(short)r2[0], (short)r2[1], (short)r2[2], (short)r2[3], (short)r3[0], (short)r3[1], (short)r3[2], (short)r3[3]};
}
__device__ __forceinline__ void tr_frag4(unsigned base, const TrLane& tl, unsigned c, bf16x8& f0, bf16x8& f1, bf16x8& f2, bf16x8& f3) {
    const unsigned a0 = base + tl.L0 + ((c << 5) ^ tl.X0), a1 = base + tl.L1 + ((c << 5) ^ tl.X1), a2 = base + tl.L0 + (((c + 1u) << 5) ^ tl.X0), a3 = base + tl.L1 + (((c + 1u) << 5) ^ tl.X1);
    u16x4 r0, r1, r2, r3, r4, r5, r6, r7;
    asm volatile("ds_read_b64_tr_b16 %0, %8\n\tds_read_b64_tr_b16 %1, %9\n\tds_read_b64_tr_b16 %2, %8 offset:8192\n\tds_read_b64_tr_b16 %3, %9 offset:8192\n\t"
                 "ds_read_b64_tr_b16 %4, %10\n\tds_read_b64_tr_b16 %5, %11\n\tds_read_b64_tr_b16 %6, %10 offset:8192\n\tds_read_b64_tr_b16 %7, %11 offset:8192\n\ts_waitcnt lgkmcnt(0)"
                 : "=&v"(r0), "=&v"(r1), "=&v"(r2), "=&v"(r3), "=&v"(r4), "=&v"(r5), "=&v"(r6), "=&v"(r7) : "v"(a0), "v"(a1), "v"(a2), "v"(a3) : "memory");
    f0 = (bf16x8){(short)r0[0], (short)r0[1], (short)r0[2], (short)r0[3], (short)r1[0], (short)r1[1], (short)r1[2], (short)r1[3]};
    f1 = (bf16x8){(short)r2[0], (short)r2[1], (short)r2[2], (short)r2[3], (short)r3[0], (short)r3[1], (short)r3[2], (short)r3[3]};
    f2 = (bf16x8){(short)r4[0], (short)r4[1], (short)r4[2], (short)r4[3], (short)r5[0], (short)r5[1], (short)r5[2], (short)r5[3]};
    f3 = (bf16x8){(short)r6[0], (short)r6[1], (short)r6[2], (short)r6[3], (short)r7[0], (short)r7[1], (short)r7[2], (short)r7[3]};
}
__device__ __forceinline__ unsigned cvtpk(float lo, float hi) { return pk2(lo, hi); }
__device__ __forceinline__ unsigned cvtpk_pin(float lo, float hi) { unsigned r; asm volatile("v_cvt_pk_bf16_f32 %0, %1, %2\n\ts_nop 1" : "=v"(r) : "v"(lo), "v"(hi)); return r; }

constexpr int GLA_PREP_STRIDE = 264;

__device__ __forceinline__ void gla_prep_unit(Frame& F, int unit, const bf16* Z, const bf16* H, const bf16* WlraT, const float* wgk2, const float* bgk, bf16* QT, bf16* KH, bf16* AI, float* GAM) {
    const Tix T = tix();
    const int b = unit >> 8, h = (unit >> 6) & 3, c = unit & 63;
    const int d4 = 4 * T.lane, seg = T.wave;
    const int r = T.lane & 15, g = T.lane >> 4;
    LAS bf16* QA = (LAS bf16*)F.lds; LAS bf16* KA = QA + 64 * GLA_PREP_STRIDE; LAS float* tots = (LAS float*)(KA + 64 * GLA_PREP_STRIDE);
    LAS float* lrp = tots + 2048;
    const size_t rowc = (size_t)b * SEQ + c * 64;
    __syncthreads();
    {
      const int tl = T.wave & 3, kh = T.wave >> 2; f32x4 acc = (f32x4){0.f, 0.f, 0.f, 0.f};
      const bf16* hp = H + (rowc + 16 * tl + r) * D + kh * 1024 + 8 * g; const bf16* wp = WlraT + (size_t)r * D + kh * 1024 + 8 * g;
#pragma unroll 16
      for (int s = 0; s < 32; ++s) acc = __builtin_amdgcn_mfma_f32_16x16x32_bf16(*(const bf16x8*)(hp + 32 * s), *(const bf16x8*)(wp + 32 * s), acc, 0, 0, 0);
#pragma unroll
      for (int e = 0; e < 4; ++e) lrp[(kh * 64 + 16 * tl + 4 * g + e) * 16 + r] = acc[e]; }
    const size_t row0 = rowc + seg * 8;
    v2u qv[8], kv[8];
#pragma unroll
    for (int t = 0; t < 8; ++t) { qv[t] = *(const v2u*)(Z + (row0 + t) * NZ + ZQA + h * 256 + d4); kv[t] = *(const v2u*)(Z + (row0 + t) * NZ + ZKA + h * 256 + d4); }
    __syncthreads();
    f32x4 cum[8]; f32x4 run = (f32x4){0.f, 0.f, 0.f, 0.f};
    { f32x4 w[16];
#pragma unroll
      for (int rr = 0; rr < 16; ++rr) w[rr] = *(const f32x4*)(wgk2 + rr * 1024 + h * 256 + d4);
      const f32x4 bb = *(const f32x4*)(bgk + h * 256 + d4);
#pragma unroll
      for (int t = 0; t < 8; ++t) { const int tk = seg * 8 + t; f32x4 x = bb;
#pragma unroll
          for (int r4 = 0; r4 < 4; ++r4) { const f32x4 l0 = *(const LAS f32x4*)(lrp + tk * 16 + 4 * r4), l1 = *(const LAS f32x4*)(lrp + (64 + tk) * 16 + 4 * r4);
              x += (l0.x + l1.x) * w[4 * r4] + (l0.y + l1.y) * w[4 * r4 + 1] + (l0.z + l1.z) * w[4 * r4 + 2] + (l0.w + l1.w) * w[4 * r4 + 3]; }
#pragma unroll
          for (int j = 0; j < 4; ++j) run[j] += (fminf(x[j], 0.f) - __logf(1.0f + __expf(-fabsf(x[j])))) * (1.0f / 16.0f);
          cum[t] = run; } }
    *(LAS f32x4*)(tots + seg * 256 + d4) = run;
    __syncthreads();
    f32x4 add = (f32x4){0.f, 0.f, 0.f, 0.f}, bmid = add, bl = add;
#pragma unroll
    for (int s = 0; s < 8; ++s) { const f32x4 ts = *(const LAS f32x4*)(tots + s * 256 + d4); if (s < seg) add += ts; if (s < 4) bmid += ts; bl += ts; }
#pragma unroll
    for (int t = 0; t < 8; ++t) { const f32x4 bt = cum[t] + add; const size_t row = row0 + t; const int tk = seg * 8 + t;
        f32x4 q, k; q[0] = __uint_as_float(qv[t].x << 16); q[1] = __uint_as_float(qv[t].x & 0xffff0000u); q[2] = __uint_as_float(qv[t].y << 16); q[3] = __uint_as_float(qv[t].y & 0xffff0000u);
        k[0] = __uint_as_float(kv[t].x << 16); k[1] = __uint_as_float(kv[t].x & 0xffff0000u); k[2] = __uint_as_float(kv[t].y << 16); k[3] = __uint_as_float(kv[t].y & 0xffff0000u);
        q = q * 0.0625f;
        f32x4 o0, o1, o2, o3;
#pragma unroll
        for (int j = 0; j < 4; ++j) { o0[j] = q[j] * __expf(bt[j]); o1[j] = k[j] * __expf(bl[j] - bt[j]); o2[j] = q[j] * __expf(bt[j] - bmid[j]); o3[j] = k[j] * __expf(bmid[j] - bt[j]); }
        v2u w0, w1, w2, w3; w0.x = pk2(o0[0], o0[1]); w0.y = pk2(o0[2], o0[3]); w1.x = pk2(o1[0], o1[1]); w1.y = pk2(o1[2], o1[3]); w2.x = pk2(o2[0], o2[1]); w2.y = pk2(o2[2], o2[3]); w3.x = pk2(o3[0], o3[1]); w3.y = pk2(o3[2], o3[3]);
        *(v2u*)(QT + row * 1024 + h * 256 + d4) = w0; *(v2u*)(KH + row * 1024 + h * 256 + d4) = w1;
        *(LAS v2u*)(QA + tk * GLA_PREP_STRIDE + d4) = w2; *(LAS v2u*)(KA + tk * GLA_PREP_STRIDE + d4) = w3; }
    if (seg == 0) { f32x4 eg; eg[0] = __expf(bl[0]); eg[1] = __expf(bl[1]); eg[2] = __expf(bl[2]); eg[3] = __expf(bl[3]); *(f32x4*)(GAM + (size_t)unit * 256 + d4) = eg; }
    __syncthreads();
#pragma unroll
    for (int x = 0; x < 2; ++x) { const int tt = 2 * T.wave + x, j = tt >> 2, sb = tt & 3;
        f32x4 acc = (f32x4){0.f, 0.f, 0.f, 0.f};
        if (sb <= j) {
#pragma unroll
            for (int ks = 0; ks < 8; ++ks) { const bf16x8 a = *(const LAS bf16x8*)(QA + (16 * j + r) * GLA_PREP_STRIDE + 32 * ks + 8 * g), bb = *(const LAS bf16x8*)(KA + (16 * sb + r) * GLA_PREP_STRIDE + 32 * ks + 8 * g);
                acc = __builtin_amdgcn_mfma_f32_16x16x32_bf16(a, bb, acc, 0, 0, 0); } }
        bf16* ap = AI + (size_t)unit * 4096;
#pragma unroll
        for (int e = 0; e < 4; ++e) { const int t = 16 * j + 4 * g + e, s = 16 * sb + r; ap[t * 64 + s] = (bf16)f2bf(s <= t ? acc[e] : 0.f); } }
}

constexpr int GL_KH = 0, GL_QT = 32768, GL_V = 65536, GL_A = 81920, GL_GAM = 90112, GL_END = 91136;
template <bool OUT>
__device__ __forceinline__ void gla_pass(Frame& F, int worker, const bf16* Z, const bf16* QT, const bf16* KH, const bf16* AI, const float* GAM, float* GST, float* GAMS, float* OB, float* state_out) {
    const Tix T = tix();
    const int lane = T.lane, wave = T.wave, r = lane & 15, g = lane >> 4;
    const int grp = worker >> 2, qs = worker & 3, b = grp >> 5, h = (grp >> 3) & 3, sc = grp & 7;
    const unsigned lbase = (unsigned)(size_t)F.lds; const TrLane tl = tr_lane((unsigned)lane);
    f32x4 S[16];
#pragma unroll
    for (int i = 0; i < 16; ++i) S[i] = (f32x4){0.f, 0.f, 0.f, 0.f};
    if (OUT) {
        const f32x4* gp = (const f32x4*)(GST + ((((size_t)grp * 4 + qs) * 8 + wave) * 16) * 256) + lane;
#pragma unroll
        for (int i = 0; i < 16; ++i) S[i] = gp[64 * i];
    }
    const int srow = T.tid >> 4, sch = T.tid & 15;
    v4u pk[2][2], pq[2][2], pv[2], pa; f32x4 pg;
    const size_t seq0 = (size_t)b * SEQ + sc * 512;
    const unsigned tko = (unsigned)(srow * 1024 + 8 * sch) * 2u, tvo = (unsigned)(srow * NZ + 8 * sch) * 2u;
#define GLA_LOAD(cc) do { const size_t rw = seq0 + (cc) * 64; const size_t un = (size_t)((b * 4 + h) * 64 + sc * 8 + (cc)); \
        const char* kb = (const char*)(KH + rw * 1024 + h * 256); const char* qb = (const char*)(QT + rw * 1024 + h * 256); const char* vb = (const char*)(Z + rw * NZ + ZVA + h * 512 + qs * 128); \
        _Pragma("unroll") for (int hh = 0; hh < 2; ++hh) _Pragma("unroll") for (int u = 0; u < 2; ++u) { \
            pk[hh][u] = *(const v4u*)(kb + (hh * 256 + u * 65536) + tko); \
            if (OUT) pq[hh][u] = *(const v4u*)(qb + (hh * 256 + u * 65536) + tko); } \
        _Pragma("unroll") for (int u = 0; u < 2; ++u) pv[u] = *(const v4u*)(vb + (size_t)u * (32 * NZ * 2) + tvo); \
        if (OUT) pa = *(const v4u*)((const char*)(AI + un * 4096) + (unsigned)T.tid * 16u); \
        if (T.tid < 64) pg = *(const f32x4*)((const char*)(GAM + un * 256) + (unsigned)T.tid * 16u); } while (0)
    GLA_LOAD(0);
    for (int c = 0; c < 8; ++c) {
        __syncthreads();
#pragma unroll
        for (int hh = 0; hh < 2; ++hh)
#pragma unroll
            for (int u = 0; u < 2; ++u) { *(LAS v4u*)(F.lds + GL_KH + hh * 16384 + offb(srow + 32 * u, sch)) = pk[hh][u]; if (OUT) *(LAS v4u*)(F.lds + GL_QT + hh * 16384 + offb(srow + 32 * u, sch)) = pq[hh][u]; }
#pragma unroll
        for (int u = 0; u < 2; ++u) *(LAS v4u*)(F.lds + GL_V + offb(srow + 32 * u, sch)) = pv[u];
        if (OUT) { const int ar = T.tid >> 3, ach = T.tid & 7; *(LAS v4u*)(F.lds + GL_A + 128 * ar + 16 * (ach ^ (ar & 7))) = pa; }
        if (T.tid < 64) *(LAS f32x4*)(F.lds + GL_GAM + 16 * T.tid) = pg;
        __syncthreads();
        if (c + 1 < 8) GLA_LOAD(c + 1);
        bf16x8 V0, V1; tr_frag2(lbase + GL_V, tl, (unsigned)wave, V0, V1);
        if (OUT) {
            const size_t orow0 = seq0 + c * 64;
            const unsigned mr = ((unsigned)(r & 3) << 2) | ((unsigned)(r >> 2) & 3u);
            const unsigned ql0 = 256u * r + 8u * (g & 1) + 16u * (((unsigned)(g >> 1)) ^ (mr & 3u)), ql1 = 256u * r + 8u * (g & 1) + 16u * ((((unsigned)(g >> 1)) | 2u) ^ (mr & 3u)), qx = (mr >> 2) << 6;
            const unsigned al0 = 128u * r + 16u * (((unsigned)g) ^ (unsigned)(r & 7)), al1 = 128u * r + 16u * ((4u + (unsigned)g) ^ (unsigned)(r & 7));
#pragma unroll 1
            for (int j = 0; j < 4; ++j) {
                f32x4 acc = (f32x4){0.f, 0.f, 0.f, 0.f};
                { const bf16x8 a0 = *(const LAS bf16x8*)(F.lds + GL_A + 2048 * j + al0), a1 = *(const LAS bf16x8*)(F.lds + GL_A + 2048 * j + al1);
                  acc = __builtin_amdgcn_mfma_f32_16x16x32_bf16(V0, a0, acc, 0, 0, 0); acc = __builtin_amdgcn_mfma_f32_16x16x32_bf16(V1, a1, acc, 0, 0, 0); }
#pragma unroll
                for (int s = 0; s < 8; ++s) {
                    const unsigned qo = GL_QT + (unsigned)(s >> 2) * 16384u + 4096u * j + ((64u * (s & 3)) ^ qx);
                    const v2u lo = *(const LAS v2u*)(F.lds + qo + ql0), hi = *(const LAS v2u*)(F.lds + qo + ql1);
                    const v4u w = (v4u){lo.x, lo.y, hi.x, hi.y};
                    const v4u sw = (v4u){cvtpk_pin(S[2 * s][0], S[2 * s][1]), cvtpk_pin(S[2 * s][2], S[2 * s][3]), cvtpk_pin(S[2 * s + 1][0], S[2 * s + 1][1]), cvtpk_pin(S[2 * s + 1][2], S[2 * s + 1][3])};
                    acc = __builtin_amdgcn_mfma_f32_16x16x32_bf16(__builtin_bit_cast(bf16x8, sw), __builtin_bit_cast(bf16x8, w), acc, 0, 0, 0); }
                { v2u ow; ow.x = pk2(acc[0], acc[1]); ow.y = pk2(acc[2], acc[3]);     *(v2u*)((bf16*)OB + (orow0 + 16 * j + r) * 2048 + h * 512 + qs * 128 + 16 * wave + 4 * g) = ow; }
            }
        }
#pragma unroll
        for (int i = 0; i < 16; i += 2) {
            const f32x4 gm0 = *(const LAS f32x4*)(F.lds + GL_GAM + 4 * (16 * i + 4 * g)), gm1 = *(const LAS f32x4*)(F.lds + GL_GAM + 4 * (16 * (i + 1) + 4 * g));
            bf16x8 k0, k1, k2, k3; tr_frag4(lbase + GL_KH + (i >> 3) * 16384, tl, (unsigned)(i & 7), k0, k1, k2, k3);
            f32x4 s0 = S[i] * gm0, s1 = S[i + 1] * gm1;
            s0 = __builtin_amdgcn_mfma_f32_16x16x32_bf16(k0, V0, s0, 0, 0, 0); s1 = __builtin_amdgcn_mfma_f32_16x16x32_bf16(k2, V0, s1, 0, 0, 0);
            S[i] = __builtin_amdgcn_mfma_f32_16x16x32_bf16(k1, V1, s0, 0, 0, 0); S[i + 1] = __builtin_amdgcn_mfma_f32_16x16x32_bf16(k3, V1, s1, 0, 0, 0);
        }
    }
#undef GLA_LOAD
    if (!OUT) {
        f32x4* gp = (f32x4*)(GST + ((((size_t)grp * 4 + qs) * 8 + wave) * 16) * 256) + lane;
#pragma unroll
        for (int i = 0; i < 16; ++i) gp[64 * i] = S[i];
        if (qs == 0 && wave == 0) {
            f32x4 gt = (f32x4){1.f, 1.f, 1.f, 1.f};
            for (int c = 0; c < 8; ++c) gt = gt * *(const f32x4*)(GAM + ((size_t)((b * 4 + h) * 64 + sc * 8 + c)) * 256 + 4 * lane);
            *(f32x4*)(GAMS + (size_t)grp * 256 + 4 * lane) = gt; }
    } else if (sc == 7) {
#pragma unroll
        for (int i = 0; i < 16; ++i)
#pragma unroll
            for (int e = 0; e < 4; ++e) state_out[(((size_t)b * 4 + h) * 256 + 16 * i + 4 * g + e) * 512 + qs * 128 + 16 * wave + r] = S[i][e];
    }
    __syncthreads();
}

constexpr int GM_W = 0, GM_V = 32768, GM_END = 98304;
__device__ __forceinline__ void gm_mix_unit(Frame& F, int unit, const bf16* Z, const bf16* VNB, const float* ws_, const float* bs, bf16* OABC) {
    const Tix T = tix();
    const int lane = T.lane, wave = T.wave, r = lane & 15, g4 = lane >> 4;
    const int n = unit >> 2, grp = unit & 3; const size_t row0 = (size_t)n * 128;
    __syncthreads();
#pragma unroll
    for (int i = 0; i < 4; ++i) { const int ci = T.tid + 512 * i, row = ci >> 4, ch = ci & 15; const float* wp = ws_ + ((size_t)grp * 128 + row) * 128 + 8 * ch;
        const f32x4 a = *(const f32x4*)wp, b = *(const f32x4*)(wp + 4); const int s0 = 8 * ch;
        v4u o; o.x = pk2(s0 + 0 <= row ? a.x : 0.f, s0 + 1 <= row ? a.y : 0.f); o.y = pk2(s0 + 2 <= row ? a.z : 0.f, s0 + 3 <= row ? a.w : 0.f);
        o.z = pk2(s0 + 4 <= row ? b.x : 0.f, s0 + 5 <= row ? b.y : 0.f); o.w = pk2(s0 + 6 <= row ? b.z : 0.f, s0 + 7 <= row ? b.w : 0.f);
        *(LAS v4u*)(F.lds + GM_W + offb((unsigned)row, (unsigned)ch)) = o; }
#pragma unroll
    for (int i = 0; i < 8; ++i) { const int ci = T.tid + 512 * i, row = ci >> 5, c32 = ci & 31;
        const v4u v = *(const v4u*)(VNB + (row0 + row) * 1024 + grp * 256 + 8 * c32);
        *(LAS v4u*)(F.lds + GM_V + (c32 >> 4) * 32768 + offb((unsigned)row, (unsigned)(c32 & 15))) = v; }
    __syncthreads();
    const unsigned lbase = (unsigned)(size_t)F.lds; const TrLane tl = tr_lane((unsigned)lane);
    bf16x8 Bf[2][4];
#pragma unroll
    for (int x = 0; x < 2; ++x) { const unsigned ct = 2u * wave + x;
        const unsigned vb = lbase + GM_V + (ct >> 3) * 32768u;
        tr_frag2(vb, tl, ct & 7u, Bf[x][0], Bf[x][1]); tr_frag2(vb + 16384u, tl, ct & 7u, Bf[x][2], Bf[x][3]); }
    const unsigned mr = ((unsigned)(r & 3) << 2) | ((unsigned)(r >> 2) & 3u);
#pragma unroll
    for (int j = 0; j < 8; ++j) {
        f32x4 acc0 = (f32x4){0.f, 0.f, 0.f, 0.f}, acc1 = acc0;
#pragma unroll
        for (int ks = 0; ks <= (j >> 1); ++ks) {
            const bf16x8 a = *(const LAS bf16x8*)(F.lds + GM_W + 256u * (16 * j + r) + 16u * (((unsigned)(4 * ks + g4)) ^ mr));
            acc0 = __builtin_amdgcn_mfma_f32_16x16x32_bf16(Bf[0][ks], a, acc0, 0, 0, 0); acc1 = __builtin_amdgcn_mfma_f32_16x16x32_bf16(Bf[1][ks], a, acc1, 0, 0, 0); }
        const int t = 16 * j + r; const size_t row = row0 + t; const float bb = bs[grp * 128 + t];
#pragma unroll
        for (int x = 0; x < 2; ++x) { const int c = grp * 256 + 32 * wave + 16 * x + 4 * g4; const f32x4 av = x ? acc1 : acc0;
            const v2u uq = *(const v2u*)(Z + row * NZ + ZUB + c);
            v2u o; o.x = pk2(geluf_(__uint_as_float(uq.x << 16)) * (av[0] + bb), geluf_(__uint_as_float(uq.x & 0xffff0000u)) * (av[1] + bb));
            o.y = pk2(geluf_(__uint_as_float(uq.y << 16)) * (av[2] + bb), geluf_(__uint_as_float(uq.y & 0xffff0000u)) * (av[3] + bb));
            *(v2u*)(OABC + row * 4096 + 2048 + c) = o; }
    }
}

constexpr int SW_K = 0, SW_V = 32768, SW_END = 65536;
__device__ __forceinline__ void swa_unit(Frame& F, int unit, const bf16* Z, const float* sinks, bf16* OABC) {
    const Tix T = tix();
    const int lane = T.lane, wave = T.wave, r = lane & 15, g = lane >> 4;
    const int kv = unit & 3, n = (unit >> 2) & 31, b = unit >> 7;
    const size_t rowq0 = (size_t)b * SEQ + n * 128;
    __syncthreads();
#pragma unroll
    for (int i = 0; i < 4; ++i) { const int ci = T.tid + 512 * i, key = ci >> 3, ch = ci & 7;
        v4u kk = (v4u){0u, 0u, 0u, 0u}, vv = kk;
        if (n > 0 || key >= 128) { const bf16* zp = Z + (rowq0 - 128 + key) * NZ + kv * 64 + 8 * ch; kk = *(const v4u*)(zp + ZKC); vv = *(const v4u*)(zp + ZVC); }
        const unsigned o = 128u * key + 16u * ((unsigned)ch ^ (unsigned)(key & 7));
        *(LAS v4u*)(F.lds + SW_K + o) = kk; *(LAS v4u*)(F.lds + SW_V + o) = vv; }
    __syncthreads();
    const int head = kv * 4 + (wave >> 1), qh = wave & 1;
    const float slope = exp2f(-0.5f * (float)(head + 1)), sink = sinks[head];
    const unsigned lbase = (unsigned)(size_t)F.lds;
    bf16x8 qfa[4][2];
#pragma unroll
    for (int qt = 0; qt < 4; ++qt)
#pragma unroll
        for (int ks = 0; ks < 2; ++ks) qfa[qt][ks] = *(const bf16x8*)(Z + (rowq0 + 64 * qh + 16 * qt + r) * NZ + ZQC + head * 64 + 32 * ks + 8 * g);
#pragma unroll
    for (int qt = 0; qt < 4; ++qt) {
        const int i0 = 64 * qh + 16 * qt, a = i0 >> 4;
        const size_t qrow = rowq0 + i0 + r;
        bf16x8 qf[2]; qf[0] = qfa[qt][0]; qf[1] = qfa[qt][1];
        f32x4 st[10];
#pragma unroll
        for (int t = 0; t < 9; ++t) { const int krow = 16 * (a + t) + r; f32x4 acc = (f32x4){0.f, 0.f, 0.f, 0.f};
#pragma unroll
            for (int ks = 0; ks < 2; ++ks) { const bf16x8 kf = *(const LAS bf16x8*)(F.lds + SW_K + 128u * krow + 16u * (((unsigned)(4 * ks + g)) ^ (unsigned)(krow & 7)));
                acc = __builtin_amdgcn_mfma_f32_16x16x32_bf16(kf, qf[ks], acc, 0, 0, 0); }
            st[t] = acc; }
        st[9] = (f32x4){0.f, 0.f, 0.f, 0.f};
        const int iq = i0 + r; float mx = sink;
#pragma unroll
        for (int t = 0; t < 9; ++t)
#pragma unroll
            for (int e = 0; e < 4; ++e) { const int j = 16 * (a + t) + 4 * g + e, dist = 128 + iq - j; const bool ok = dist >= 0 && dist < 128 && (n > 0 || j >= 128);
                const float s = ok ? st[t][e] * 0.125f - slope * (float)dist : -1e30f; st[t][e] = s; mx = fmaxf(mx, s); }
        mx = fmaxf(mx, __shfl_xor(mx, 16)); mx = fmaxf(mx, __shfl_xor(mx, 32));
        float sum = 0.f;
#pragma unroll
        for (int t = 0; t < 9; ++t)
#pragma unroll
            for (int e = 0; e < 4; ++e) { const float p = __expf(st[t][e] - mx); st[t][e] = p; sum += p; }
        sum += __shfl_xor(sum, 16); sum += __shfl_xor(sum, 32);
        const float inv = 1.0f / (sum + __expf(sink - mx));
        f32x4 o[4];
#pragma unroll
        for (int dt = 0; dt < 4; ++dt) o[dt] = (f32x4){0.f, 0.f, 0.f, 0.f};
#pragma unroll
        for (int pr = 0; pr < 5; ++pr) {
            const v4u pw = (v4u){cvtpk(st[2 * pr][0], st[2 * pr][1]), cvtpk(st[2 * pr][2], st[2 * pr][3]), cvtpk(st[2 * pr + 1][0], st[2 * pr + 1][1]), cvtpk(st[2 * pr + 1][2], st[2 * pr + 1][3])};
            const bf16x8 pf = __builtin_bit_cast(bf16x8, pw);
            const int q4 = r >> 2, p4 = r & 3;
            const int k0 = 16 * (a + 2 * pr) + 4 * g + q4; int k1 = k0 + 16; if (k1 > 255) k1 = 255;
            const unsigned b0 = lbase + SW_V + 128u * k0 + 8u * (p4 & 1), b1 = lbase + SW_V + 128u * k1 + 8u * (p4 & 1);
            const unsigned x0 = (unsigned)(k0 & 7), x1 = (unsigned)(k1 & 7), ph = (unsigned)(p4 >> 1);
            u16x4 r0, r1, r2, r3, r4, r5, r6, r7;
            asm volatile("ds_read_b64_tr_b16 %0, %8\n\tds_read_b64_tr_b16 %1, %9\n\tds_read_b64_tr_b16 %2, %10\n\tds_read_b64_tr_b16 %3, %11\n\t"
                         "ds_read_b64_tr_b16 %4, %12\n\tds_read_b64_tr_b16 %5, %13\n\tds_read_b64_tr_b16 %6, %14\n\tds_read_b64_tr_b16 %7, %15\n\ts_waitcnt lgkmcnt(0)"
                         : "=&v"(r0), "=&v"(r1), "=&v"(r2), "=&v"(r3), "=&v"(r4), "=&v"(r5), "=&v"(r6), "=&v"(r7)
                         : "v"(b0 + 16u * ((0u + ph) ^ x0)), "v"(b1 + 16u * ((0u + ph) ^ x1)), "v"(b0 + 16u * ((2u + ph) ^ x0)), "v"(b1 + 16u * ((2u + ph) ^ x1)),
                           "v"(b0 + 16u * ((4u + ph) ^ x0)), "v"(b1 + 16u * ((4u + ph) ^ x1)), "v"(b0 + 16u * ((6u + ph) ^ x0)), "v"(b1 + 16u * ((6u + ph) ^ x1)) : "memory");
            const bf16x8 v0 = (bf16x8){(short)r0[0], (short)r0[1], (short)r0[2], (short)r0[3], (short)r1[0], (short)r1[1], (short)r1[2], (short)r1[3]};
            const bf16x8 v1 = (bf16x8){(short)r2[0], (short)r2[1], (short)r2[2], (short)r2[3], (short)r3[0], (short)r3[1], (short)r3[2], (short)r3[3]};
            const bf16x8 v2 = (bf16x8){(short)r4[0], (short)r4[1], (short)r4[2], (short)r4[3], (short)r5[0], (short)r5[1], (short)r5[2], (short)r5[3]};
            const bf16x8 v3 = (bf16x8){(short)r6[0], (short)r6[1], (short)r6[2], (short)r6[3], (short)r7[0], (short)r7[1], (short)r7[2], (short)r7[3]};
            o[0] = __builtin_amdgcn_mfma_f32_16x16x32_bf16(v0, pf, o[0], 0, 0, 0); o[1] = __builtin_amdgcn_mfma_f32_16x16x32_bf16(v1, pf, o[1], 0, 0, 0);
            o[2] = __builtin_amdgcn_mfma_f32_16x16x32_bf16(v2, pf, o[2], 0, 0, 0); o[3] = __builtin_amdgcn_mfma_f32_16x16x32_bf16(v3, pf, o[3], 0, 0, 0);
        }
        bf16* op = OABC + qrow * 4096 + 3072 + head * 64 + 4 * g;
#pragma unroll
        for (int dt = 0; dt < 4; ++dt) { v2u w; w.x = pk2(o[dt][0] * inv, o[dt][1] * inv); w.y = pk2(o[dt][2] * inv, o[dt][3] * inv); *(v2u*)(op + 16 * dt) = w; }
    }
}

__device__ __forceinline__ void swa_sample_wave(Frame& F, int item, const bf16* Z, const float* sinks, const float* ck, const float* cv, bf16* OABC) {
    const Tix T = tix();
    const int lane = T.lane, b = item >> 4, head = item & 15, kv = head >> 2; const size_t row = MP + b;
    LAS float* sq = (LAS float*)(F.lds + T.wave * 1024); LAS float* sp = sq + 64;
    const float slope = exp2f(-0.5f * (float)(head + 1)), sink = sinks[head];
    sq[lane] = bf2f(Z[row * NZ + ZQC + head * 64 + lane]);
    LDS_WAIT();
    float s2[2];
#pragma unroll
    for (int u = 0; u < 2; ++u) { const int j = 1 + lane + 64 * u;
        float s = 0.f;
        if (j < 128) { const float* kp = ck + ((size_t)(b * 128 + j) * 4 + kv) * 64;
#pragma unroll
            for (int d4 = 0; d4 < 16; ++d4) { const f32x4 kk = *(const f32x4*)(kp + 4 * d4); const f32x4 qq = *(const LAS f32x4*)(sq + 4 * d4); s += (qq.x * kk.x + qq.y * kk.y) + (qq.z * kk.z + qq.w * kk.w); } }
        else { const bf16* kp = Z + row * NZ + ZKC + kv * 64;
#pragma unroll
            for (int d = 0; d < 64; ++d) s += sq[d] * bf2f(kp[d]); }
        s2[u] = s * 0.125f - slope * (float)(128 - j); }
    float mx = fmaxf(fmaxf(s2[0], s2[1]), sink);
#pragma unroll
    for (int o = 1; o < 64; o <<= 1) mx = fmaxf(mx, __shfl_xor(mx, o));
    const float p0 = __expf(s2[0] - mx), p1 = __expf(s2[1] - mx);
    const float inv = 1.0f / (wave_sum(p0 + p1) + __expf(sink - mx));
    sp[lane] = p0; sp[64 + lane] = p1;
    LDS_WAIT();
    { const int jq = lane >> 4, d4 = 4 * (lane & 15); f32x4 acc = (f32x4){0.f, 0.f, 0.f, 0.f};
      f32x4 vv[32];
#pragma unroll
      for (int i = 0; i < 32; ++i) { const int jj = 4 * i + jq;
          if (jj < 127) vv[i] = *(const f32x4*)(cv + ((size_t)(b * 128 + jj + 1) * 4 + kv) * 64 + d4);
          else { const v2u w = *(const v2u*)(Z + row * NZ + ZVC + kv * 64 + d4); vv[i] = (f32x4){__uint_as_float(w.x << 16), __uint_as_float(w.x & 0xffff0000u), __uint_as_float(w.y << 16), __uint_as_float(w.y & 0xffff0000u)}; } }
#pragma unroll
      for (int i = 0; i < 32; ++i) acc += vv[i] * sp[4 * i + jq];
#pragma unroll
      for (int j = 0; j < 4; ++j) { acc[j] += __shfl_xor(acc[j], 16); acc[j] += __shfl_xor(acc[j], 32); }
      if (jq == 0) { v2u w; w.x = pk2(acc[0] * inv, acc[1] * inv); w.y = pk2(acc[2] * inv, acc[3] * inv); *(v2u*)(OABC + row * 4096 + 3072 + head * 64 + d4) = w; } }
    LDS_WAIT();
}

constexpr int MD_PITCH = 208;
__device__ __forceinline__ void mod_direct(Frame& F, const bf16* CA  , const float* wada  , const float* bada  , float* MOD  ) {
    const Tix T = tix();
    const int lane = T.lane, wave = T.wave, r = lane & 15, g = lane >> 4;
    for (int sl = (int)blockIdx.x; sl < 256; sl += F.G) {
        const int l = sl >> 7, n0 = (sl & 127) * 96;
        const float* W = wada + (size_t)l * D * NADA + n0;
        f32x4 acc[7];
#pragma unroll
        for (int i = 0; i < 7; ++i) acc[i] = (f32x4){0.f, 0.f, 0.f, 0.f};
        f32x4 pw[6];
        const unsigned sk0 = (unsigned)(T.tid / 24), sq0 = (unsigned)(T.tid % 24);
#define MD_LOAD(kb) do { unsigned kk = sk0, q = sq0; _Pragma("unroll") for (int i = 0; i < 6; ++i) { pw[i] = *(const f32x4*)(W + (size_t)((kb) * 128 + kk) * NADA + 4 * q); q += 8; kk += 21; if (q >= 24) { q -= 24; kk += 1; } } } while (0)
        MD_LOAD(0);
        const unsigned lbase = (unsigned)(size_t)F.lds;
        for (int kb = 0; kb < 16; ++kb) {
            __syncthreads();
            { unsigned kk = sk0, q = sq0;
#pragma unroll
              for (int i = 0; i < 6; ++i) { v2u w; w.x = pk2(pw[i].x, pw[i].y); w.y = pk2(pw[i].z, pw[i].w); *(LAS v2u*)(F.lds + kk * MD_PITCH + 8 * q) = w; q += 8; kk += 21; if (q >= 24) { q -= 24; kk += 1; } } }
            __syncthreads();
            if (kb + 1 < 16) MD_LOAD(kb + 1);
            bf16x8 af[4], ag[4];
#pragma unroll
            for (int k4 = 0; k4 < 4; ++k4) { af[k4] = *(const bf16x8*)(CA + (size_t)(16 * wave + r) * D + kb * 128 + 32 * k4 + 8 * g); ag[k4] = *(const bf16x8*)(CA + (size_t)(128 + r) * D + kb * 128 + 32 * k4 + 8 * g); }
#pragma unroll
            for (int ks = 0; ks < 4; ++ks) {
                const bf16x8 a0 = af[ks], a8 = ag[ks];
                const unsigned q4 = (unsigned)(r >> 2), p4 = (unsigned)(r & 3);
                const unsigned a_lo = lbase + (32u * ks + 8u * g + q4) * MD_PITCH + 8u * p4, a_hi = a_lo + 4u * MD_PITCH;
                u16x4 t0, t1, t2, t3, t4, t5, t6, t7, t8, t9, ta, tb;
                asm volatile("ds_read_b64_tr_b16 %0, %12\n\tds_read_b64_tr_b16 %1, %13\n\tds_read_b64_tr_b16 %2, %12 offset:32\n\tds_read_b64_tr_b16 %3, %13 offset:32\n\t"
                             "ds_read_b64_tr_b16 %4, %12 offset:64\n\tds_read_b64_tr_b16 %5, %13 offset:64\n\tds_read_b64_tr_b16 %6, %12 offset:96\n\tds_read_b64_tr_b16 %7, %13 offset:96\n\t"
                             "ds_read_b64_tr_b16 %8, %12 offset:128\n\tds_read_b64_tr_b16 %9, %13 offset:128\n\tds_read_b64_tr_b16 %10, %12 offset:160\n\tds_read_b64_tr_b16 %11, %13 offset:160\n\ts_waitcnt lgkmcnt(0)"
                             : "=&v"(t0), "=&v"(t1), "=&v"(t2), "=&v"(t3), "=&v"(t4), "=&v"(t5), "=&v"(t6), "=&v"(t7), "=&v"(t8), "=&v"(t9), "=&v"(ta), "=&v"(tb) : "v"(a_lo), "v"(a_hi) : "memory");
#define MD_FR(lo, hi) (bf16x8){(short)lo[0], (short)lo[1], (short)lo[2], (short)lo[3], (short)hi[0], (short)hi[1], (short)hi[2], (short)hi[3]}
                const bf16x8 bfr[6] = {MD_FR(t0, t1), MD_FR(t2, t3), MD_FR(t4, t5), MD_FR(t6, t7), MD_FR(t8, t9), MD_FR(ta, tb)};
#undef MD_FR
#pragma unroll
                for (int nt = 0; nt < 6; ++nt) {
                    acc[nt] = __builtin_amdgcn_mfma_f32_16x16x32_bf16(a0, bfr[nt], acc[nt], 0, 0, 0);
                    if (nt == wave) acc[6] = __builtin_amdgcn_mfma_f32_16x16x32_bf16(a8, bfr[nt], acc[6], 0, 0, 0);
                }
            }
        }
#undef MD_LOAD
        float* mo = MOD + (size_t)l * 256 * NADA; const float* bb = bada + (size_t)l * NADA;
#pragma unroll
        for (int nt = 0; nt < 6; ++nt) { const int col = n0 + 16 * nt + r; const float bv = bb[col];
#pragma unroll
            for (int e = 0; e < 4; ++e) mo[(size_t)(16 * wave + 4 * g + e) * NADA + col] = acc[nt][e] + bv; }
        if (wave < 6) { const int col = n0 + 16 * wave + r; const float bv = bb[col];
#pragma unroll
            for (int e = 0; e < 4; ++e) mo[(size_t)(128 + 4 * g + e) * NADA + col] = acc[6][e] + bv; }
        __syncthreads();
    }
}

__device__ __forceinline__ void gla_scan(Frame& F, float* GST, const float* GAMS) {
    const Tix T = tix();
    const int gw = F.vcu * NWAVES + T.wave, NGW = F.G * NWAVES, g = T.lane >> 4;
    for (int item = gw; item < 8 * 4 * 8 * 16; item += NGW) {
        const int i = item & 15, w = (item >> 4) & 7, qs = (item >> 7) & 3, bh = item >> 9;
        f32x4 G[8], Gm[8];
#pragma unroll
        for (int sc = 0; sc < 8; ++sc) { const int grp = bh * 8 + sc;
            G[sc] = *((const f32x4*)(GST + ((((size_t)grp * 4 + qs) * 8 + w) * 16 + i) * 256) + T.lane);
            Gm[sc] = *(const f32x4*)(GAMS + (size_t)grp * 256 + 16 * i + 4 * g); }
        f32x4 S = G[0] * 0.0f;
#pragma unroll
        for (int sc = 0; sc < 8; ++sc) { const int grp = bh * 8 + sc;
            *((f32x4*)(GST + ((((size_t)grp * 4 + qs) * 8 + w) * 16 + i) * 256) + T.lane) = S;
            S = Gm[sc] * S + G[sc]; }
    }
}
constexpr int NPH = 27;
#ifndef EN_CONV
#define EN_CONV 1
#endif
#ifndef EN_MOD
#define EN_MOD 1
#endif
#ifndef EN_NORM
#define EN_NORM 1
#endif
#ifndef EN_WIN
#define EN_WIN 1
#endif
#ifndef EN_GK
#define EN_GK 1
#endif
#ifndef EN_GLAN
#define EN_GLAN 1
#endif
#ifndef EN_MIXA
#define EN_MIXA 1
#endif
#ifndef EN_MIXB
#define EN_MIXB 1
#endif
#ifndef EN_PROJ
#define EN_PROJ 1
#endif
#ifndef EN_WO
#define EN_WO 1
#endif
#ifndef EN_FFI
#define EN_FFI 1
#endif
#ifndef EN_FFO
#define EN_FFO 1
#endif
#ifndef EN_FINAL
#define EN_FINAL 1
#endif
#ifndef MK_PROBE
#define MK_PROBE 0
#endif
#ifndef MK_REP_K
#define MK_REP_K 0
#endif
#ifndef MK_REP_N
#define MK_REP_N 0
#endif
#ifndef MK_REP_VAR
#define MK_REP_VAR 0
#endif
#ifndef MK_ONE_LAUNCH
#define MK_ONE_LAUNCH 1
#endif
typedef const __attribute__((address_space(4))) Prm* KPrm;
__device__ __forceinline__ KPrm kargs() { KPrm p = (KPrm)__builtin_amdgcn_kernarg_segment_ptr(); asm volatile("" : "+s"(p)); return p; }
#define PH_BEGIN KPrm K = kargs(); unsigned char* ws = K->ws; (void)ws;
__global__ void __launch_bounds__(NT, 2) mega_fwd(Prm P_unused) {
    extern __shared__ __attribute__((aligned(16))) unsigned char lds_raw[];
    Frame F;
    F.lds = (LAS unsigned char*)lds_raw;
    F.G = gridDim.x; { const int bx = blockIdx.x; F.vcu = (F.G % 8 == 0) ? (bx % 8) * (F.G / 8) + bx / 8 : bx; }
    volatile LAS unsigned* MISC = (volatile LAS unsigned*)(F.lds + MISC_OFF);
    if (threadIdx.x < 64) MISC[threadIdx.x] = 0u;
    __syncthreads();
    int lo, hi;
    XcdBarrier bar;
    { KPrm K = kargs(); lo = K->ph_lo; hi = K->ph_hi; unsigned* ctl = (unsigned*)(K->ws + WS_CTL);
      bar.bar = ctl + CW_BAR; bar.x = 0; bar.st = nullptr;
      if (hi - lo > 1) bar = xcd_barrier_post(ctl + CW_BAR, MISC + 8); }
#define IN(k) (lo <= (k) && (k) < hi)
#define SEAM(k) do { if (IN(k) && IN((k) + 1)) xcd_barrier(bar); } while (0)
#define WSP(T, off) ((T*)(ws + (off)))

    if (EN_CONV && IN(0)) { phase_convert(F); }
    SEAM(0);
    if (EN_MOD && IN(1)) { PH_BEGIN mod_direct(F, WSP(const bf16, WS_CA), K->in[I_WADA], K->in[I_BADA], WSP(float, WS_MOD)); }
    SEAM(1);
#if 0
    SEAM(0);
    if (EN_MOD && IN(1)) {
        PH_BEGIN
        const int c = (int)blockIdx.x, l = c / 48;
        if (l < 2) {
            pg8::Gemm g{WSP(const bf16, WS_CA), WSP(const bf16, WS_WADA) + (size_t)l * NADA * D, 256, NADA, D, D};
            pg8::StaticOrder S; S.init(256, NADA, 1 << 20, c - 48 * l, D);
            pg8::EpiF32 E{WSP(float, WS_MOD) + (size_t)l * 256 * NADA, NADA, K->in[I_BADA] + (size_t)l * NADA};
            pg8::gemm_phase<pg8::EpiF32, pg8::StaticOrder, true, true>(F.lds, g, S, E);
        }
    }
    SEAM(1);
#endif

    for (int l = 0; l < 2; ++l) {
        const int pb = 2 + 12 * l;
        if (EN_NORM && IN(pb + 0)) { PH_BEGIN phase_norm_t<false>(F, WSP(float, WS_X), K->in[I_N1W] + (size_t)l * D, WSP(const float, WS_MOD) + (size_t)l * 256 * NADA, MOD_SH1, MOD_SC1, WSP(bf16, WS_H), nullptr, WSP(const float, WS_PART + 16 * MiB), l == 0 ? 0 : 11, l == 0 ? K->in[I_XP] : nullptr); }
        SEAM(pb + 0);
        if (EN_WIN && IN(pb + 1)) {
            PH_BEGIN
            pg8::Gemm g{WSP(const bf16, WS_H), WSP(const bf16, WS_WIN) + (size_t)l * NZW * D, MT, NZ, D, D};
            pg8::StaticOrder S; S.init(MT, NZ, F.G, (int)blockIdx.x, D);
            pg8::EpiZ E{WSP(bf16, WS_Z), NZ, ZGT / 256, K->var};
            pg8::gemm_phase<pg8::EpiZ, pg8::StaticOrder, true, true>(F.lds, g, S, E);
        }
        SEAM(pb + 1);
        if (IN(pb + 2)) {
            PH_BEGIN
            const bf16* Zb = WSP(const bf16, WS_Z); const bf16* Hb = WSP(const bf16, WS_H); const bf16* Wl = WSP(const bf16, WS_WIN) + (size_t)l * NZW * D + (size_t)ZLR * D;
            const float* wgk2 = K->in[I_WGK2] + (size_t)l * 16 * 1024; const float* bgk = K->in[I_BGK] + (size_t)l * 1024;
            const int ow = (int)blockIdx.x, OW = F.G;
            for (int half = 0; half < 2; ++half) {
                if ((half == 0) == ((ow & 1) == 1)) {
                    if (EN_MIXA && !(K->var & 8)) for (int u = ow; u < 512; u += OW) gla_sample_unit(F, u, Zb, Hb, Wl, wgk2, bgk, K->in[I_SGLA] + (size_t)l * 128 * 4 * 256 * 512, K->out + O_SGS + (size_t)l * 128 * 4 * 256 * 512, K->in[I_GLANW] + (size_t)l * 512, WSP(bf16, WS_OABC));
                } else {
                    if (EN_GLAN && !(K->var & 16)) for (int u = ow; u < 512; u += OW) gla_prep_unit(F, u, Zb, Hb, Wl, wgk2, bgk, WSP(bf16, WS_QT), WSP(bf16, WS_KH), WSP(bf16, WS_AI), WSP(float, WS_GAM));
                    if (EN_MIXA && !(K->var & 32)) {
                        __syncthreads();
                        if (!(K->var & 64)) gm_ln_rows(F, ow, OW, Zb, K->in[I_GMNW] + (size_t)l * 1024, K->in[I_GMNB] + (size_t)l * 1024, WSP(bf16, WS_VNB), K->out + O_GMV + (size_t)l * 128 * 1024, K->in[I_GMWS] + (size_t)l * 4 * 128 * 128, K->in[I_GMBS] + (size_t)l * 4 * 128, WSP(bf16, WS_OABC));
                        if (!(K->var & 128)) for (int u = ow; u < 256; u += OW) swa_unit(F, u, Zb, K->in[I_SINK] + (size_t)l * 16, WSP(bf16, WS_OABC));
                        __syncthreads();
                        if (!(K->var & 256)) for (int it = ow * NWAVES + tix().wave; it < MS * 16; it += OW * NWAVES) swa_sample_wave(F, it, Zb, K->in[I_SINK] + (size_t)l * 16, K->in[I_CK] + (size_t)l * 128 * 128 * 256, K->in[I_CV] + (size_t)l * 128 * 128 * 256, WSP(bf16, WS_OABC));
                        __syncthreads();
                        cache_outs(F, ow, OW, l, Zb, K->out);
                    }
                }
            }
        }
        SEAM(pb + 2);
        if (IN(pb + 3)) {
            PH_BEGIN
            if (EN_GLAN) for (int w = (int)blockIdx.x; w < 256; w += F.G) gla_pass<false>(F, w, WSP(const bf16, WS_Z), WSP(const bf16, WS_QT), WSP(const bf16, WS_KH), WSP(const bf16, WS_AI), WSP(const float, WS_GAM), WSP(float, WS_GST), WSP(float, WS_GAMS), nullptr, nullptr);
            if (EN_MIXB) for (int u = (int)blockIdx.x; u < 256; u += F.G) gm_mix_unit(F, u, WSP(const bf16, WS_Z), WSP(const bf16, WS_VNB), K->in[I_GMWS] + (size_t)l * 4 * 128 * 128, K->in[I_GMBS] + (size_t)l * 4 * 128, WSP(bf16, WS_OABC));
        }
        SEAM(pb + 3);
        if (EN_GLAN && IN(pb + 4)) { PH_BEGIN gla_scan(F, WSP(float, WS_GST), WSP(const float, WS_GAMS)); }
        SEAM(pb + 4);
        if (IN(pb + 5)) {
            PH_BEGIN
            if (EN_GLAN) for (int w = (int)blockIdx.x; w < 256; w += F.G) gla_pass<true>(F, w, WSP(const bf16, WS_Z), WSP(const bf16, WS_QT), WSP(const bf16, WS_KH), WSP(const bf16, WS_AI), WSP(const float, WS_GAM), WSP(float, WS_GST), WSP(float, WS_GAMS), WSP(float, WS_OB), K->out + O_SGP + (size_t)l * 2 * 4 * 256 * 512);
        }
        SEAM(pb + 5);
        if (EN_MIXB && IN(pb + 6)) { PH_BEGIN gla_fin(F, WSP(const float, WS_OB), WSP(const bf16, WS_Z), K->in[I_GLANW] + (size_t)l * 512, WSP(bf16, WS_OABC)); }
        SEAM(pb + 6);
        if (EN_PROJ && IN(pb + 7)) {
            PH_BEGIN
            pg8::Gemm g{WSP(const bf16, WS_OABC), WSP(const bf16, WS_WPRJ) + (size_t)l * D * 4096, MT, D, 4096, 4096};
            pg8::MiniOrder S; S.init(F.G, (int)blockIdx.x, 4096, 8, K->var);
            pg8::EpiProjR E{WSP(const bf16, WS_Z), NZ, ZGT, WSP(float, WS_PART), WSP(bf16, WS_MG), MP, K->var};
            pg8::gemm_phase<pg8::EpiProjR, pg8::MiniOrder, true, true>(F.lds, g, S, E);
        }
        SEAM(pb + 7);
        if (EN_WO && IN(pb + 8)) {
            PH_BEGIN
            pg8::Gemm g{WSP(const bf16, WS_MG), WSP(const bf16, WS_WO) + (size_t)l * D * D, MT, D, D, D};
            pg8::MiniOrder S; S.init(F.G, (int)blockIdx.x, D, 4, K->var);
            {
              const Tix T = tix(); pg8::Unit u;
              for (int i = 0; S.next(i, u); ++i) if (u.pm >= 32) { const int k0 = 64 * u.kt0, kw = 16 * u.nt;
                  for (int idx0 = T.tid; idx0 < 128 * kw; idx0 += 4 * NT) {
                      f32x4 pv[4][8];
#pragma unroll
                      for (int q = 0; q < 4; ++q) { const int idx = idx0 + q * NT, r = idx / kw, c = k0 + 4 * (idx % kw);
#pragma unroll
                          for (int s = 0; s < 8; ++s) pv[q][s] = *(const f32x4*)(WSP(const float, WS_PART) + ((size_t)s * 128 + r) * D + c); }
#pragma unroll
                      for (int q = 0; q < 4; ++q) { const int idx = idx0 + q * NT, r = idx / kw, c = k0 + 4 * (idx % kw);
                          const f32x4 v = ((pv[q][0] + pv[q][1]) + (pv[q][2] + pv[q][3])) + ((pv[q][4] + pv[q][5]) + (pv[q][6] + pv[q][7]));
                          v2u w; w.x = pk2(v.x, v.y); w.y = pk2(v.z, v.w); *(v2u*)(WSP(bf16, WS_MG) + (size_t)(MP + r) * D + c) = w; } }
                  for (int idx = T.tid; idx < 128 * kw; idx += NT) { const int r = 128 + idx / kw, c = k0 + 4 * (idx % kw); *(v2u*)(WSP(bf16, WS_MG) + (size_t)(MP + r) * D + c) = (v2u){0u, 0u}; } }
              VM_WAIT(); __syncthreads(); }
            pg8::EpiResid E{WSP(float, WS_X), l == 0 ? K->in[I_XP] : WSP(const float, WS_X), WSP(const float, WS_MOD) + (size_t)l * 256 * NADA + MOD_G1, NADA, WSP(float, WS_PART + 8 * MiB), MP, K->var};
            pg8::gemm_phase<pg8::EpiResid, pg8::MiniOrder, true, true>(F.lds, g, S, E);
        }
        SEAM(pb + 8);
        if (EN_NORM && IN(pb + 9)) { PH_BEGIN phase_norm_t<false>(F, WSP(float, WS_X), K->in[I_N2W] + (size_t)l * D, WSP(const float, WS_MOD) + (size_t)l * 256 * NADA, MOD_SH2, MOD_SC2, WSP(bf16, WS_H), nullptr, WSP(const float, WS_PART + 8 * MiB), 8); }
        SEAM(pb + 9);
        if (EN_FFI && IN(pb + 10)) {
            PH_BEGIN
            pg8::Gemm g{WSP(const bf16, WS_H), WSP(const bf16, WS_WFI) + (size_t)l * 2 * FF * D, MT, 2 * FF, D, D};
            pg8::StaticOrder S; S.init(MT, 2 * FF, F.G, (int)blockIdx.x, D);
            pg8::EpiSwiGLU E{WSP(bf16, WS_ACT), FF};
            pg8::gemm_phase<pg8::EpiSwiGLU, pg8::StaticOrder, true, true>(F.lds, g, S, E);
        }
        SEAM(pb + 10);
        if (EN_FFO && IN(pb + 11)) {
            PH_BEGIN
            pg8::Gemm g{WSP(const bf16, WS_ACT), WSP(const bf16, WS_WFO) + (size_t)l * D * FF, MT, D, FF, FF};
            pg8::MiniOrder S; S.init(F.G, (int)blockIdx.x, FF, 8, K->var);
            pg8::EpiResid E{WSP(float, WS_X), WSP(const float, WS_X), WSP(const float, WS_MOD) + (size_t)l * 256 * NADA + MOD_G2, NADA, WSP(float, WS_PART + 16 * MiB), MP, K->var};
            pg8::gemm_phase<pg8::EpiResid, pg8::MiniOrder, true, true>(F.lds, g, S, E);
        }
        SEAM(pb + 11);
    }
    if (EN_FINAL && IN(26)) { PH_BEGIN phase_norm_t<true>(F, WSP(float, WS_X), K->in[I_FNW], nullptr, 0, 0, nullptr, K->out, WSP(const float, WS_PART + 16 * MiB), 11); }
#undef IN
#undef SEAM
}

extern "C" void kernel_launch(void* const* d_in, const int* in_sizes, int n_in, void* d_out, int out_size, void* d_ws, size_t ws_size, hipStream_t stream) {
    static int grid = 0;
    if (grid == 0) {
        if (n_in != N_IN || (size_t)out_size != O_END || ws_size < WS_END) { fprintf(stderr, "kernel_launch: unexpected problem (n_in %d, out %d, ws %zu); nothing launched\n", n_in, out_size, ws_size); grid = -1; return; }
        int dev = 0, cus = 0, per_cu = 0;
        if (hipGetDevice(&dev) != hipSuccess || hipDeviceGetAttribute(&cus, hipDeviceAttributeMultiprocessorCount, dev) != hipSuccess) { grid = -1; return; }
        if (hipFuncSetAttribute((const void*)mega_fwd, hipFuncAttributeMaxDynamicSharedMemorySize, LDS_BYTES) != hipSuccess) { fprintf(stderr, "kernel_launch: hipFuncSetAttribute failed\n"); grid = -1; return; }
        if (hipOccupancyMaxActiveBlocksPerMultiprocessor(&per_cu, (const void*)mega_fwd, NT, LDS_BYTES) != hipSuccess || per_cu < 1) { fprintf(stderr, "kernel_launch: occupancy query says %d\n", per_cu); }
        (void)hipGetLastError();
        grid = cus;
        if (grid < 128) { fprintf(stderr, "kernel_launch: this build needs >= 128 CUs (mini-unit deal)\n"); grid = -1; return; }
    }
    if (grid < 0) return;
    (void)hipMemsetAsync((char*)d_ws + WS_CTL, 0, CTL_ZERO_BYTES, stream);
    Prm p{};
    for (int i = 0; i < N_IN; ++i) p.in[i] = (const float*)d_in[i];
    p.out = (float*)d_out; p.ws = (unsigned char*)d_ws;
#if MK_ONE_LAUNCH
    p.ph_lo = 0; p.ph_hi = NPH;
    hipLaunchKernelGGL(mega_fwd, dim3(grid), dim3(NT), LDS_BYTES, stream, p);
#if MK_PROBE
    for (int i = 0; i < MK_REP_N; ++i) { p.ph_lo = MK_REP_K; p.ph_hi = MK_REP_K + 1; p.var = MK_REP_VAR; hipLaunchKernelGGL(mega_fwd, dim3(grid), dim3(NT), LDS_BYTES, stream, p); }
#endif
#else
    for (int k = 0; k < NPH; ++k) { p.ph_lo = k; p.ph_hi = k + 1; hipLaunchKernelGGL(mega_fwd, dim3(grid), dim3(NT), LDS_BYTES, stream, p); }
#endif
}
```

Measured before the change: 3.487 ms.

## Fuse cond SiLU into mod GEMM, overlap convert with mod, share GLA low-rank work

Computes the SiLU of the conditioning vectors inside mod_direct straight into LDS, which removes the CA staging buffer and one barrier seam, and runs phase_convert concurrently with mod_direct on alternating block groups. GLA prep units are now paired per head pair so the second unit reuses the low-rank projection kept in LDS, and the mixer work is spread round-robin across three job types. Sample-row loads in the norm are prefetched before the prompt-row work, padding rows are zeroed directly in H, and divides and sqrt are replaced with hardware rcp/rsq. The fast reciprocal and rsqrt give slightly lower precision, and the keep_lra reuse relies on the LDS low-rank data surviving between consecutive prep calls.

```diff
diff --git a/kernel.hip b/kernel.hip
--- a/kernel.hip
+++ b/kernel.hip
@@ -399,7 +399,7 @@
     for (int o = 1; o < 64; o <<= 1) v += __shfl_xor(v, o);
     return v;
 }
-__device__ __forceinline__ float sigmoidf_(float x) { return 1.0f / (1.0f + __expf(-x)); }
+__device__ __forceinline__ float sigmoidf_(float x) { return __builtin_amdgcn_rcpf(1.0f + __expf(-x)); }
 __device__ __forceinline__ float siluf_(float x) { return x * sigmoidf_(x); }
 __device__ __forceinline__ float geluf_(float x) { return x * sigmoidf_(1.5957691216057308f * (x + 0.044715f * x * x * x)); }
 __device__ __forceinline__ float logsigmoidf_(float x) { return fminf(x, 0.f) - log1pf(expf(-fabsf(x))); }
@@ -523,22 +523,23 @@
             for (int it = gw; it < d.items; it += NGW) conv_item(d.W, d.K, d.N, d.WT, d.ld, d.koff, d.mode, scr, it, T.lane);
         }
     }
-    { bf16* CA = (bf16*)(ws + WS_CA);
-      for (int i = blockIdx.x * NT + T.tid; i < 256 * D; i += F.G * NT) { const int r = i >> 11, c = i & 2047; float v = 0.f;
-          if (r < 2) v = Pk->in[I_CP][r * D + c]; else if (r < 130) v = Pk->in[I_CS][(r - 2) * D + c];
-          CA[i] = (bf16)f2bf(r < 130 ? siluf_(v) : 0.f); } }
     { f32x4* X4 = (f32x4*)(ws + WS_X); const f32x4* xp = (const f32x4*)Pk->in[I_XP]; const f32x4* xs = (const f32x4*)Pk->in[I_XS];
       (void)xp;
-      for (int i = MP * D / 4 + blockIdx.x * NT + T.tid; i < MT * D / 4; i += F.G * NT) { const int r = i >> 9;
-          X4[i] = r < MR ? xs[i - MP * D / 4] : (f32x4){0.f, 0.f, 0.f, 0.f}; } }
+      for (int i = MP * D / 4 + blockIdx.x * NT + T.tid; i < MR * D / 4; i += F.G * NT) X4[i] = xs[i - MP * D / 4]; }
 }
 
 template <bool FINAL>
 __device__ __forceinline__ void phase_norm_t(Frame& F, float* X, const float* nw, const float* mod, int sh_off, int sc_off, bf16* H, float* out, const float* part, int nsl, const float* Xp = nullptr  ) {
     const Tix T = tix();
     const int gw = F.vcu * NWAVES + T.wave, NGW = F.G * NWAVES;
-    const int nit = FINAL ? MP : MP + (MT - MR);
+    const int nit = MP;
     f32x4 vn[8];
+    const int sr0 = (int)blockIdx.x; f32x4 dx = (f32x4){0.f, 0.f, 0.f, 0.f}, dpp[11];
+#pragma unroll
+    for (int s = 0; s < 11; ++s) dpp[s] = (f32x4){0.f, 0.f, 0.f, 0.f};
+    if (sr0 < MS) { dx = *(const f32x4*)(X + (size_t)(MP + sr0) * D + 4 * T.tid);
+#pragma unroll
+        for (int s = 0; s < 11; ++s) if (s < nsl) dpp[s] = *(const f32x4*)(part + ((size_t)s * 128 + sr0) * D + 4 * T.tid); }
     const float* Xs = Xp ? Xp : X;
     if (gw < nit) { const int row = gw < MP ? gw : gw + MS; const f32x4* xr = (const f32x4*)((row < MP ? Xs : X) + (size_t)row * D) + T.lane;
 #pragma unroll
@@ -553,7 +554,7 @@
             for (int j = 0; j < 8; ++j) vn[j] = xr[64 * j]; }
 #pragma unroll
         for (int j = 0; j < 8; ++j) s += (v[j].x * v[j].x + v[j].y * v[j].y) + (v[j].z * v[j].z + v[j].w * v[j].w);
-        const float rstd = 1.0f / sqrtf(wave_sum(s) * (1.0f / D) + EPS);
+        const float rstd = __builtin_amdgcn_rsqf(wave_sum(s) * (1.0f / D) + EPS);
         if (FINAL) { f32x4* o = (f32x4*)(out + (size_t)row * D) + T.lane;
 #pragma unroll
             for (int j = 0; j < 8; ++j) { const f32x4 w = *(const f32x4*)(nw + 4 * (T.lane + 64 * j)); o[64 * j] = (v[j] * rstd) * w; } }
@@ -564,22 +565,23 @@
                 const f32x4 y = (v[j] * rstd) * w * (sc + 1.0f) + sh;
                 v2u q; q.x = pk2(y.x, y.y); q.y = pk2(y.z, y.w); o[64 * j] = q; } }
     }
+    if (!FINAL) for (int i = F.G - 1 - (int)blockIdx.x; i < MT - MR; i += F.G) *(v2u*)(H + (size_t)(MR + i) * D + 4 * T.tid) = (v2u){0u, 0u};
     LAS float* red = (LAS float*)F.lds;
     for (int sr = (int)blockIdx.x; sr < MS; sr += F.G) {
         const int row = MP + sr, c = 4 * T.tid;
-        f32x4 x = *(const f32x4*)(X + (size_t)row * D + c);
-        { f32x4 pp[11];
-#pragma unroll
-          for (int s = 0; s < 11; ++s) pp[s] = s < nsl ? *(const f32x4*)(part + ((size_t)s * 128 + sr) * D + c) : (f32x4){0.f, 0.f, 0.f, 0.f};
-#pragma unroll
-          for (int s = 0; s < 11; ++s) x += pp[s]; }
+        f32x4 x = dx;
+        if (sr != sr0) { x = *(const f32x4*)(X + (size_t)row * D + c);
+#pragma unroll
+          for (int s = 0; s < 11; ++s) dpp[s] = s < nsl ? *(const f32x4*)(part + ((size_t)s * 128 + sr) * D + c) : (f32x4){0.f, 0.f, 0.f, 0.f}; }
+#pragma unroll
+        for (int s = 0; s < 11; ++s) x += dpp[s];
         if (nsl > 0) *(f32x4*)(X + (size_t)row * D + c) = x;
         const float ss = wave_sum((x.x * x.x + x.y * x.y) + (x.z * x.z + x.w * x.w));
         __syncthreads();
         if (T.lane == 0) red[T.wave] = ss;
         __syncthreads();
         const float tot = ((red[0] + red[1]) + (red[2] + red[3])) + ((red[4] + red[5]) + (red[6] + red[7]));
-        const float rstd = 1.0f / sqrtf(tot * (1.0f / D) + EPS);
+        const float rstd = __builtin_amdgcn_rsqf(tot * (1.0f / D) + EPS);
         const f32x4 w = *(const f32x4*)(nw + c);
         if (FINAL) *(f32x4*)(out + (size_t)row * D + c) = (x * rstd) * w;
         else { const float* md = mod + (size_t)pg8::batch_of_row(row) * NADA; const f32x4 sc = *(const f32x4*)(md + sc_off + c), sh = *(const f32x4*)(md + sh_off + c);
@@ -633,7 +635,7 @@
       if (T.lane == 0) lrs[600 + T.wave] = ss;
       __syncthreads();
       const float tot = ((lrs[600] + lrs[601]) + (lrs[602] + lrs[603])) + ((lrs[604] + lrs[605]) + (lrs[606] + lrs[607]));
-      const float rstd = 1.0f / sqrtf(tot * (1.0f / 512.0f) + EPS);
+      const float rstd = __builtin_amdgcn_rsqf(tot * (1.0f / 512.0f) + EPS);
       OABC[row * 4096 + h * 512 + c] = (bf16)f2bf(t * rstd * gnw[c] * siluf_(bf2f(Z[row * NZ + ZGA + h * 512 + c]))); }
 }
 
@@ -646,7 +648,7 @@
     const float mu = wave_sum(s) * (1.0f / 1024.0f); float q = 0.f;
 #pragma unroll
     for (int i = 0; i < 16; ++i) { x[i] -= mu; q += x[i] * x[i]; }
-    const float rstd = 1.0f / sqrtf(wave_sum(q) * (1.0f / 1024.0f) + EPS);
+    const float rstd = __builtin_amdgcn_rsqf(wave_sum(q) * (1.0f / 1024.0f) + EPS);
 #pragma unroll
     for (int j = 0; j < 4; ++j) { const int c = 4 * (T.lane + 64 * j); const f32x4 w = *(const f32x4*)(nw + c), bb = *(const f32x4*)(nb + c);
         f32x4 y; y.x = x[4 * j] * rstd * w.x + bb.x; y.y = x[4 * j + 1] * rstd * w.y + bb.y; y.z = x[4 * j + 2] * rstd * w.z + bb.z; y.w = x[4 * j + 3] * rstd * w.w + bb.w;
@@ -705,7 +707,7 @@
 #pragma unroll
         for (int h = 0; h < 4; ++h) { const f32x4 a = o[2 * h], b = o[2 * h + 1];
             const float s = (a.x * a.x + a.y * a.y) + (a.z * a.z + a.w * a.w) + (b.x * b.x + b.y * b.y) + (b.z * b.z + b.w * b.w);
-            const float rstd = 1.0f / sqrtf(wave_sum(s) * (1.0f / 512.0f) + EPS);
+            const float rstd = __builtin_amdgcn_rsqf(wave_sum(s) * (1.0f / 512.0f) + EPS);
 #pragma unroll
             for (int jj = 0; jj < 2; ++jj) { const int j = 2 * h + jj, c = 4 * T.lane + 256 * jj; const f32x4 ov = o[j]; const f32x4 w = *(const f32x4*)(gnw + c);
                 const float g0 = siluf_(__uint_as_float(gq[j].x << 16)), g1 = siluf_(__uint_as_float(gq[j].x & 0xffff0000u)), g2 = siluf_(__uint_as_float(gq[j].y << 16)), g3 = siluf_(__uint_as_float(gq[j].y & 0xffff0000u));
@@ -750,7 +752,7 @@
 
 constexpr int GLA_PREP_STRIDE = 264;
 
-__device__ __forceinline__ void gla_prep_unit(Frame& F, int unit, const bf16* Z, const bf16* H, const bf16* WlraT, const float* wgk2, const float* bgk, bf16* QT, bf16* KH, bf16* AI, float* GAM) {
+__device__ __forceinline__ void gla_prep_unit(Frame& F, int unit, const bf16* Z, const bf16* H, const bf16* WlraT, const float* wgk2, const float* bgk, bf16* QT, bf16* KH, bf16* AI, float* GAM, const bool keep_lra) {
     const Tix T = tix();
     const int b = unit >> 8, h = (unit >> 6) & 3, c = unit & 63;
     const int d4 = 4 * T.lane, seg = T.wave;
@@ -759,7 +761,7 @@
     LAS float* lrp = tots + 2048;
     const size_t rowc = (size_t)b * SEQ + c * 64;
     __syncthreads();
-    {
+    if (!keep_lra) {
       const int tl = T.wave & 3, kh = T.wave >> 2; f32x4 acc = (f32x4){0.f, 0.f, 0.f, 0.f};
       const bf16* hp = H + (rowc + 16 * tl + r) * D + kh * 1024 + 8 * g; const bf16* wp = WlraT + (size_t)r * D + kh * 1024 + 8 * g;
 #pragma unroll 16
@@ -991,7 +993,7 @@
 #pragma unroll
             for (int e = 0; e < 4; ++e) { const float p = __expf(st[t][e] - mx); st[t][e] = p; sum += p; }
         sum += __shfl_xor(sum, 16); sum += __shfl_xor(sum, 32);
-        const float inv = 1.0f / (sum + __expf(sink - mx));
+        const float inv = __builtin_amdgcn_rcpf(sum + __expf(sink - mx));
         f32x4 o[4];
 #pragma unroll
         for (int dt = 0; dt < 4; ++dt) o[dt] = (f32x4){0.f, 0.f, 0.f, 0.f};
@@ -1044,7 +1046,7 @@
 #pragma unroll
     for (int o = 1; o < 64; o <<= 1) mx = fmaxf(mx, __shfl_xor(mx, o));
     const float p0 = __expf(s2[0] - mx), p1 = __expf(s2[1] - mx);
-    const float inv = 1.0f / (wave_sum(p0 + p1) + __expf(sink - mx));
+    const float inv = __builtin_amdgcn_rcpf(wave_sum(p0 + p1) + __expf(sink - mx));
     sp[lane] = p0; sp[64 + lane] = p1;
     LDS_WAIT();
     { const int jq = lane >> 4, d4 = 4 * (lane & 15); f32x4 acc = (f32x4){0.f, 0.f, 0.f, 0.f};
@@ -1062,9 +1064,10 @@
 }
 
 constexpr int MD_PITCH = 208;
-__device__ __forceinline__ void mod_direct(Frame& F, const bf16* CA  , const float* wada  , const float* bada  , float* MOD  ) {
+__device__ __forceinline__ void mod_direct(Frame& F, const float* cprm  , const float* csmp  , const float* wada  , const float* bada  , float* MOD  ) {
     const Tix T = tix();
     const int lane = T.lane, wave = T.wave, r = lane & 15, g = lane >> 4;
+    constexpr int MD_CA = 128 * MD_PITCH, CA_PITCH = 272;
     for (int sl = (int)blockIdx.x; sl < 256; sl += F.G) {
         const int l = sl >> 7, n0 = (sl & 127) * 96;
         const float* W = wada + (size_t)l * D * NADA + n0;
@@ -1074,21 +1077,25 @@
         f32x4 pw[6];
         const unsigned sk0 = (unsigned)(T.tid / 24), sq0 = (unsigned)(T.tid % 24);
 #define MD_LOAD(kb) do { unsigned kk = sk0, q = sq0; _Pragma("unroll") for (int i = 0; i < 6; ++i) { pw[i] = *(const f32x4*)(W + (size_t)((kb) * 128 + kk) * NADA + 4 * q); q += 8; kk += 21; if (q >= 24) { q -= 24; kk += 1; } } } while (0)
+        f32x4 pc[9];
+#define MD_CLOAD(kb) do { _Pragma("unroll") for (int i = 0; i < 9; ++i) { const int e = T.tid + 512 * i, m = e >> 5, q = e & 31; \
+            pc[i] = m < 2 ? *(const f32x4*)(cprm + (size_t)m * D + (kb) * 128 + 4 * q) : (m < 130 ? *(const f32x4*)(csmp + (size_t)(m - 2) * D + (kb) * 128 + 4 * q) : (f32x4){0.f, 0.f, 0.f, 0.f}); } } while (0)
         MD_LOAD(0);
         const unsigned lbase = (unsigned)(size_t)F.lds;
         for (int kb = 0; kb < 16; ++kb) {
+            MD_CLOAD(kb);
             __syncthreads();
             { unsigned kk = sk0, q = sq0;
 #pragma unroll
               for (int i = 0; i < 6; ++i) { v2u w; w.x = pk2(pw[i].x, pw[i].y); w.y = pk2(pw[i].z, pw[i].w); *(LAS v2u*)(F.lds + kk * MD_PITCH + 8 * q) = w; q += 8; kk += 21; if (q >= 24) { q -= 24; kk += 1; } } }
+#pragma unroll
+            for (int i = 0; i < 9; ++i) { const int e = T.tid + 512 * i, m = e >> 5, q = e & 31; const f32x4 c4 = pc[i];
+                v2u w; w.x = pk2(siluf_(c4.x), siluf_(c4.y)); w.y = pk2(siluf_(c4.z), siluf_(c4.w)); *(LAS v2u*)(F.lds + MD_CA + m * CA_PITCH + 8 * q) = w; }
             __syncthreads();
             if (kb + 1 < 16) MD_LOAD(kb + 1);
-            bf16x8 af[4], ag[4];
-#pragma unroll
-            for (int k4 = 0; k4 < 4; ++k4) { af[k4] = *(const bf16x8*)(CA + (size_t)(16 * wave + r) * D + kb * 128 + 32 * k4 + 8 * g); ag[k4] = *(const bf16x8*)(CA + (size_t)(128 + r) * D + kb * 128 + 32 * k4 + 8 * g); }
 #pragma unroll
             for (int ks = 0; ks < 4; ++ks) {
-                const bf16x8 a0 = af[ks], a8 = ag[ks];
+                const bf16x8 a0 = *(const LAS bf16x8*)(F.lds + MD_CA + (16 * wave + r) * CA_PITCH + 64 * ks + 16 * g), a8 = *(const LAS bf16x8*)(F.lds + MD_CA + (128 + r) * CA_PITCH + 64 * ks + 16 * g);
                 const unsigned q4 = (unsigned)(r >> 2), p4 = (unsigned)(r & 3);
                 const unsigned a_lo = lbase + (32u * ks + 8u * g + q4) * MD_PITCH + 8u * p4, a_hi = a_lo + 4u * MD_PITCH;
                 u16x4 t0, t1, t2, t3, t4, t5, t6, t7, t8, t9, ta, tb;
@@ -1106,6 +1113,7 @@
                 }
             }
         }
+#undef MD_CLOAD
 #undef MD_LOAD
         float* mo = MOD + (size_t)l * 256 * NADA; const float* bb = bada + (size_t)l * NADA;
 #pragma unroll
@@ -1211,9 +1219,12 @@
 #define SEAM(k) do { if (IN(k) && IN((k) + 1)) xcd_barrier(bar); } while (0)
 #define WSP(T, off) ((T*)(ws + (off)))
 
-    if (EN_CONV && IN(0)) { phase_convert(F); }
-    SEAM(0);
-    if (EN_MOD && IN(1)) { PH_BEGIN mod_direct(F, WSP(const bf16, WS_CA), K->in[I_WADA], K->in[I_BADA], WSP(float, WS_MOD)); }
+    if (IN(0)) {
+        for (int half = 0; half < 2; ++half) {
+            if ((half == 0) == ((((int)blockIdx.x >> 3) & 1) == 1)) { if (EN_MOD) { PH_BEGIN mod_direct(F, K->in[I_CP], K->in[I_CS], K->in[I_WADA], K->in[I_BADA], WSP(float, WS_MOD)); } }
+            else { if (EN_CONV) phase_convert(F); }
+        }
+    }
     SEAM(1);
 #if 0
     SEAM(0);
@@ -1247,11 +1258,16 @@
             const bf16* Zb = WSP(const bf16, WS_Z); const bf16* Hb = WSP(const bf16, WS_H); const bf16* Wl = WSP(const bf16, WS_WIN) + (size_t)l * NZW * D + (size_t)ZLR * D;
             const float* wgk2 = K->in[I_WGK2] + (size_t)l * 16 * 1024; const float* bgk = K->in[I_BGK] + (size_t)l * 1024;
             const int ow = (int)blockIdx.x, OW = F.G;
-            for (int half = 0; half < 2; ++half) {
-                if ((half == 0) == ((ow & 1) == 1)) {
+            for (int step = 0; step < 3; ++step) {
+                const int which = (step + ow) % 3;
+                if (which == 0) {
                     if (EN_MIXA && !(K->var & 8)) for (int u = ow; u < 512; u += OW) gla_sample_unit(F, u, Zb, Hb, Wl, wgk2, bgk, K->in[I_SGLA] + (size_t)l * 128 * 4 * 256 * 512, K->out + O_SGS + (size_t)l * 128 * 4 * 256 * 512, K->in[I_GLANW] + (size_t)l * 512, WSP(bf16, WS_OABC));
+                } else if (which == 1) {
+                    if (EN_GLAN && !(K->var & 16)) for (int p = ow; p < 256; p += OW) {
+                        const int pb_ = p >> 7, php = (p >> 6) & 1, pc = p & 63;
+#pragma unroll 1
+                        for (int i = 0; i < 2; ++i) gla_prep_unit(F, ((pb_ * 4 + 2 * php + i) << 6) + pc, Zb, Hb, Wl, wgk2, bgk, WSP(bf16, WS_QT), WSP(bf16, WS_KH), WSP(bf16, WS_AI), WSP(float, WS_GAM), i == 1); }
                 } else {
-                    if (EN_GLAN && !(K->var & 16)) for (int u = ow; u < 512; u += OW) gla_prep_unit(F, u, Zb, Hb, Wl, wgk2, bgk, WSP(bf16, WS_QT), WSP(bf16, WS_KH), WSP(bf16, WS_AI), WSP(float, WS_GAM));
                     if (EN_MIXA && !(K->var & 32)) {
                         __syncthreads();
                         if (!(K->var & 64)) gm_ln_rows(F, ow, OW, Zb, K->in[I_GMNW] + (size_t)l * 1024, K->in[I_GMNB] + (size_t)l * 1024, WSP(bf16, WS_VNB), K->out + O_GMV + (size_t)l * 128 * 1024, K->in[I_GMWS] + (size_t)l * 4 * 128 * 128, K->in[I_GMBS] + (size_t)l * 4 * 128, WSP(bf16, WS_OABC));
```

After: 3.418 ms. -2.0%, faster.
